# Performance work log

Hardware: AMD Instinct MI355X
Metric: run time of the kernel (lower is better)

The kernel has to match this reference:

```python
"""Conditioned hybrid decoder layer with parallel head groups (Hymba-style).

Per layer (pre-RMSNorm, adaLN shift/scale/gate from a per-sequence condition c):
  x += 1/2 * gate1 * SwiGLU_1(mod(norm(x)))                    (macaron half-step FFN)
  h  = mod(norm(x)); one input projection -> column groups for
       [SWA-GQA q | k | v | MLA q-latent | MLA kv-latent | MLA rope-key]
       group A: sliding-window (128) GQA with per-head sinks + shared T5 rel-pos bias
       group B: multi-head latent attention (low-rank q / kv, decoupled rotary key)
  x += gate2 * W_o [A_out ; B_out]                             (concat over head groups)
  x += 1/2 * gate3 * SwiGLU_2(mod(norm(x)))                    (macaron half-step FFN)
final RMSNorm.
Inputs: x (BATCH, SEQ, D_MODEL) f32, c (BATCH, D_MODEL) f32, weights.
Output: (BATCH, SEQ, D_MODEL).
"""
import math
import jax, jax.numpy as jnp
from jax import lax
import numpy as np

D_MODEL = 1024
BATCH = 8
SEQ = 2048
DEPTH = 1

EPS = 1e-6
D_FF = 2816
FFN_RES_WEIGHT = 0.5
N_MOD = 9

SWA_HEADS = 8
SWA_KV_HEADS = 2
SWA_HEAD_DIM = 64
SWA_GROUP = SWA_HEADS // SWA_KV_HEADS
WINDOW = 128

MLA_HEADS = 4
MLA_Q_RANK = 256
MLA_KV_RANK = 128
MLA_NOPE = 128
MLA_ROPE = 64
MLA_V = 128
ROPE_THETA = 10000.0
Q_BLOCK = 128

NUM_BUCKETS = 32
MAX_DISTANCE = 128

IN_SPLITS = (SWA_HEADS * SWA_HEAD_DIM, SWA_KV_HEADS * SWA_HEAD_DIM, SWA_KV_HEADS * SWA_HEAD_DIM,
             MLA_Q_RANK, MLA_KV_RANK, MLA_ROPE)
D_IN = sum(IN_SPLITS)
MIX_OUT = SWA_HEADS * SWA_HEAD_DIM + MLA_HEADS * MLA_V


def rms_norm(x, g):
    xf = x.astype(jnp.float32)
    y = xf * lax.rsqrt(jnp.mean(xf * xf, axis=-1, keepdims=True) + EPS)
    return (y * g.astype(jnp.float32)).astype(x.dtype)


def modulate(h, shift, scale):
    return h * (1 + scale[:, None, :]) + shift[:, None, :]


def swiglu(h, w_gate, w_up, w_down):
    return (jax.nn.silu(h @ w_gate) * (h @ w_up)) @ w_down


def t5_bucket(dist):
    """Causal T5 bucket of non-negative distance q_pos - k_pos."""
    max_exact = NUM_BUCKETS // 2
    n = jnp.maximum(dist, 0)
    nf = jnp.maximum(n, 1).astype(jnp.float32)
    large = max_exact + (jnp.log(nf / max_exact) / math.log(MAX_DISTANCE / max_exact)
                         * (NUM_BUCKETS - max_exact)).astype(jnp.int32)
    large = jnp.minimum(large, NUM_BUCKETS - 1)
    return jnp.where(n < max_exact, n, large)


def rope_tables(seq, dim):
    inv = ROPE_THETA ** (-jnp.arange(0, dim, 2, dtype=jnp.float32) / dim)
    ang = jnp.arange(seq, dtype=jnp.float32)[:, None] * inv[None, :]
    return jnp.cos(ang), jnp.sin(ang)


def apply_rope(x, cos, sin):
    c = cos[None, :, None, :].astype(x.dtype)
    s = sin[None, :, None, :].astype(x.dtype)
    x1, x2 = jnp.split(x, 2, axis=-1)
    return jnp.concatenate([x1 * c - x2 * s, x2 * c + x1 * s], axis=-1)


def sliding_window_gqa(q, k, v, sinks, rel_bias):
    """q: (B,S,HQ,Dh); k,v: (B,S,HKV,Dh); banded blocks of WINDOW queries x 2*WINDOW keys."""
    B, S = q.shape[0], q.shape[1]
    nb = S // WINDOW
    qb = q.reshape(B, nb, WINDOW, SWA_KV_HEADS, SWA_GROUP, SWA_HEAD_DIM)
    kb = k.reshape(B, nb, WINDOW, SWA_KV_HEADS, SWA_HEAD_DIM)
    vb = v.reshape(B, nb, WINDOW, SWA_KV_HEADS, SWA_HEAD_DIM)
    pad_k = jnp.zeros_like(kb[:, :1])
    kk = jnp.concatenate([jnp.concatenate([pad_k, kb[:, :-1]], axis=1), kb], axis=2)
    vv = jnp.concatenate([jnp.concatenate([jnp.zeros_like(vb[:, :1]), vb[:, :-1]], axis=1), vb], axis=2)

    s = jnp.einsum('bnqhgd,bnkhd->bnhgqk', qb, kk).astype(jnp.float32) * (SWA_HEAD_DIM ** -0.5)

    qi = jnp.arange(WINDOW)[:, None]
    kj = jnp.arange(2 * WINDOW)[None, :]
    dist = qi + WINDOW - kj
    band = (dist >= 0) & (dist < WINDOW)
    blk = jnp.arange(nb)[:, None]
    key_ok = (blk > 0) | (jnp.arange(2 * WINDOW)[None, :] >= WINDOW)
    valid = band[None, :, :] & key_ok[:, None, :]

    bias = rel_bias.astype(jnp.float32)[t5_bucket(dist)]
    bias = bias.transpose(2, 0, 1).reshape(SWA_KV_HEADS, SWA_GROUP, WINDOW, 2 * WINDOW)
    s = jnp.where(valid[None, :, None, None], s + bias[None, None], -jnp.inf)

    sink = jnp.broadcast_to(sinks.astype(jnp.float32).reshape(1, 1, SWA_KV_HEADS, SWA_GROUP, 1, 1),
                            s.shape[:-1] + (1,))
    p = jax.nn.softmax(jnp.concatenate([s, sink], axis=-1), axis=-1)[..., :-1]
    o = jnp.einsum('bnhgqk,bnkhd->bnqhgd', p.astype(vv.dtype), vv)
    return o.reshape(B, S, SWA_HEADS * SWA_HEAD_DIM)


def mla_attention(q_lat, kv_lat, k_rope, q_norm, kv_norm, w_uq, w_ukv):
    """q_lat: (B,S,Rq); kv_lat: (B,S,Rkv); k_rope: (B,S,ROPE) shared over heads."""
    B, S = q_lat.shape[0], q_lat.shape[1]
    cos, sin = rope_tables(S, MLA_ROPE)
    q = (rms_norm(q_lat, q_norm) @ w_uq).reshape(B, S, MLA_HEADS, MLA_NOPE + MLA_ROPE)
    q_nope, q_rope = q[..., :MLA_NOPE], apply_rope(q[..., MLA_NOPE:], cos, sin)
    kv = (rms_norm(kv_lat, kv_norm) @ w_ukv).reshape(B, S, MLA_HEADS, MLA_NOPE + MLA_V)
    k_nope, v = kv[..., :MLA_NOPE], kv[..., MLA_NOPE:]
    k_r = apply_rope(k_rope[:, :, None, :], cos, sin)[:, :, 0, :]
    scale = (MLA_NOPE + MLA_ROPE) ** -0.5

    nb = S // Q_BLOCK
    qn = q_nope.reshape(B, nb, Q_BLOCK, MLA_HEADS, MLA_NOPE).transpose(1, 0, 2, 3, 4)
    qr = q_rope.reshape(B, nb, Q_BLOCK, MLA_HEADS, MLA_ROPE).transpose(1, 0, 2, 3, 4)
    kpos = jnp.arange(S)

    def one_block(args):
        qn_b, qr_b, i = args
        s = (jnp.einsum('bqhd,bkhd->bhqk', qn_b, k_nope)
             + jnp.einsum('bqhd,bkd->bhqk', qr_b, k_r)).astype(jnp.float32) * scale
        qpos = i * Q_BLOCK + jnp.arange(Q_BLOCK)
        s = jnp.where(kpos[None, :] <= qpos[:, None], s, -jnp.inf)
        p = jax.nn.softmax(s, axis=-1).astype(v.dtype)
        return jnp.einsum('bhqk,bkhd->bqhd', p, v)

    o = lax.map(one_block, (qn, qr, jnp.arange(nb)))
    return o.transpose(1, 0, 2, 3, 4).reshape(B, S, MLA_HEADS * MLA_V)


def token_mixing(h, w_in, q_norm, kv_norm, w_uq, w_ukv, sinks, w_o, rel_bias):
    B, S = h.shape[0], h.shape[1]
    proj = h @ w_in
    idx = np.cumsum(IN_SPLITS)[:-1].tolist()
    q_a, k_a, v_a, q_lat, kv_lat, k_rope = jnp.split(proj, idx, axis=-1)
    out_a = sliding_window_gqa(q_a.reshape(B, S, SWA_HEADS, SWA_HEAD_DIM),
                               k_a.reshape(B, S, SWA_KV_HEADS, SWA_HEAD_DIM),
                               v_a.reshape(B, S, SWA_KV_HEADS, SWA_HEAD_DIM),
                               sinks, rel_bias)
    out_b = mla_attention(q_lat, kv_lat, k_rope, q_norm, kv_norm, w_uq, w_ukv)
    return jnp.concatenate([out_a, out_b], axis=-1) @ w_o


def setup_inputs(seed: int = 0) -> dict:
    key = jax.random.key(seed)
    ks = jax.random.split(key, 24)
    L, D = DEPTH, D_MODEL

    def w(k, shape, fan_in):
        return jax.random.normal(k, shape, jnp.float32) * fan_in ** -0.5

    def gain(k, shape):
        return 1.0 + 0.05 * jax.random.normal(k, shape, jnp.float32)

    return {
        "x": jax.random.normal(ks[0], (BATCH, SEQ, D), jnp.float32),
        "c": jax.random.normal(ks[1], (BATCH, D), jnp.float32),
        "w_mod": w(ks[2], (L, D, N_MOD * D), D) * 0.5,
        "b_mod": 0.02 * jax.random.normal(ks[3], (L, N_MOD * D), jnp.float32),
        "norm_ffn1": gain(ks[4], (L, D)),
        "ffn1_gate": w(ks[5], (L, D, D_FF), D),
        "ffn1_up": w(ks[6], (L, D, D_FF), D),
        "ffn1_down": w(ks[7], (L, D_FF, D), D_FF),
        "norm_mix": gain(ks[8], (L, D)),
        "w_in": w(ks[9], (L, D, D_IN), D),
        "q_norm": gain(ks[10], (L, MLA_Q_RANK)),
        "kv_norm": gain(ks[11], (L, MLA_KV_RANK)),
        "w_uq": w(ks[12], (L, MLA_Q_RANK, MLA_HEADS * (MLA_NOPE + MLA_ROPE)), MLA_Q_RANK),
        "w_ukv": w(ks[13], (L, MLA_KV_RANK, MLA_HEADS * (MLA_NOPE + MLA_V)), MLA_KV_RANK),
        "sinks": 0.5 * jax.random.normal(ks[14], (L, SWA_HEADS), jnp.float32),
        "w_o": w(ks[15], (L, MIX_OUT, D), MIX_OUT),
        "norm_ffn2": gain(ks[16], (L, D)),
        "ffn2_gate": w(ks[17], (L, D, D_FF), D),
        "ffn2_up": w(ks[18], (L, D, D_FF), D),
        "ffn2_down": w(ks[19], (L, D_FF, D), D_FF),
        "rel_bias": 0.5 * jax.random.normal(ks[20], (NUM_BUCKETS, SWA_HEADS), jnp.float32),
        "norm_final": gain(ks[21], (D,)),
    }


def reference(x, c, w_mod, b_mod, norm_ffn1, ffn1_gate, ffn1_up, ffn1_down, norm_mix, w_in,
              q_norm, kv_norm, w_uq, w_ukv, sinks, w_o, norm_ffn2, ffn2_gate, ffn2_up, ffn2_down,
              rel_bias, norm_final):
    c_act = jax.nn.silu(c)
    for l in range(DEPTH):
        mod = c_act @ w_mod[l] + b_mod[l]
        sh1, sc1, g1, sh2, sc2, g2, sh3, sc3, g3 = jnp.split(mod, N_MOD, axis=-1)

        h = modulate(rms_norm(x, norm_ffn1[l]), sh1, sc1)
        x = x + FFN_RES_WEIGHT * g1[:, None, :] * swiglu(h, ffn1_gate[l], ffn1_up[l], ffn1_down[l])

        h = modulate(rms_norm(x, norm_mix[l]), sh2, sc2)
        x = x + g2[:, None, :] * token_mixing(h, w_in[l], q_norm[l], kv_norm[l], w_uq[l], w_ukv[l],
                                              sinks[l], w_o[l], rel_bias)

        h = modulate(rms_norm(x, norm_ffn2[l]), sh3, sc3)
        x = x + FFN_RES_WEIGHT * g3[:, None, :] * swiglu(h, ffn2_gate[l], ffn2_up[l], ffn2_down[l])
    return rms_norm(x, norm_final)
```

## Files before the change

kernel.hip:

```cpp
#include <hip/hip_runtime.h>
#include <cstdio>
#include <cstdint>

namespace pg8 {
#define PG8_LAS __attribute__((address_space(3)))
typedef unsigned short bf16_t;
typedef short bf16x8 __attribute__((ext_vector_type(8)));
typedef float f32x4 __attribute__((ext_vector_type(4)));
typedef unsigned u32x4 __attribute__((ext_vector_type(4)));
constexpr int BM = 256, BK = 64, HALF = 128, HTB = HALF * BK * 2  , STAGE_BYTES = 8 * HTB, NXCD = 8, WGM = 8;

__host__ __device__ __forceinline__ int lds_byte(int r, int c) { const int st = (r >> 4) * 2 + (c >> 5), rr = r & 15, cc = c & 31, ob = rr * 64 + cc * 2; return st * 1024 + (ob ^ (((ob >> 9) & 1) << 5)); }
__host__ __device__ __forceinline__ void stage_rc(int b, int& R, int& C) { const int st = b / 1024, sb = b % 1024, swz = sb ^ (((sb >> 9) & 1) << 5); R = (st >> 1) * 16 + swz / 64; C = (st & 1) * 32 + (swz % 64) / 2; }
__host__ __device__ __forceinline__ int perm32(int rho) { const int n = rho >> 4, i = rho & 15; return 8 * (i >> 2) + 4 * n + (i & 3); }

struct Unit { int pm, pn; };
struct Gemm { const bf16_t* A; const bf16_t* Bt; int M, N, K; };

struct StaticOrder {
    int nM, nN, nwg, G, c;
    __host__ __device__ void init(int M, int N, int G_, int c_) { nM = M / BM; nN = N / BM; nwg = nM * nN; G = G_; c = c_; }
    __host__ __device__ bool next(int i, Unit& u) const {
        const long L = (long)i * G + c; if (L >= nwg) return false;
        int wgid = (int)L; { const int q = nwg / NXCD, r = nwg % NXCD, xcd = wgid % NXCD, off = wgid / NXCD; wgid = (xcd < r ? xcd * (q + 1) : r * (q + 1) + (xcd - r) * q) + off; }
        const int nig = WGM * nN, gid = wgid / nig, fm = gid * WGM, gsz = (nM - fm) < WGM ? (nM - fm) : WGM;
        u.pm = fm + ((wgid % nig) % gsz); u.pn = (wgid % nig) / gsz; return true;
    }
    __device__ __forceinline__ void a_ready(const Unit&) const {}
    __device__ __forceinline__ void done(const Unit&) const {}
};

__device__ __forceinline__ unsigned cvt_pk_bf16(float lo, float hi) { unsigned r; asm volatile("v_cvt_pk_bf16_f32 %0, %1, %2" : "=v"(r) : "v"(lo), "v"(hi)); return r; }

struct EpiBf16 {
    static constexpr bool PERM = true, AFTER_DRAIN = false;
    bf16_t* O; int ldc;
    __device__ __forceinline__ void operator()(const f32x4 (&acc)[2][2][4][2], const Unit& u, int wr, int wc, int fr, int fq) const {
        const int row0 = u.pm * BM + wr * 64 + fr; const int col0 = u.pn * BM + wc * 32 + 8 * fq;
#pragma unroll
        for (int ai = 0; ai < 2; ++ai)
#pragma unroll
            for (int m = 0; m < 4; ++m) { bf16_t* rowp = O + (size_t)(row0 + ai * HALF + m * 16) * ldc + col0;
#pragma unroll
                for (int bj = 0; bj < 2; ++bj) { const f32x4 v0 = acc[ai][bj][m][0], v1 = acc[ai][bj][m][1];
                    u32x4 w; w.x = cvt_pk_bf16(v0[0], v0[1]); w.y = cvt_pk_bf16(v0[2], v0[3]); w.z = cvt_pk_bf16(v1[0], v1[1]); w.w = cvt_pk_bf16(v1[2], v1[3]);
                    *(u32x4*)(rowp + bj * HALF) = w; } }
    }
};
__device__ __forceinline__ float silu_f(float x) { return x * __builtin_amdgcn_rcpf(1.0f + __expf(-x)); }
struct EpiSwiglu {
    static constexpr bool PERM = true, AFTER_DRAIN = false;
    bf16_t* O; int ldc;
    __device__ __forceinline__ void operator()(const f32x4 (&acc)[2][2][4][2], const Unit& u, int wr, int wc, int fr, int fq) const {
        const int row0 = u.pm * BM + wr * 64 + fr; const int col0 = u.pn * HALF + wc * 32 + 8 * fq;
#pragma unroll
        for (int ai = 0; ai < 2; ++ai)
#pragma unroll
            for (int m = 0; m < 4; ++m) { bf16_t* rowp = O + (size_t)(row0 + ai * HALF + m * 16) * ldc + col0;
                const f32x4 g0 = acc[ai][0][m][0], g1 = acc[ai][0][m][1], u0 = acc[ai][1][m][0], u1 = acc[ai][1][m][1];
                float a[8];
#pragma unroll
                for (int j = 0; j < 4; ++j) { a[j] = silu_f(g0[j]) * u0[j]; a[4 + j] = silu_f(g1[j]) * u1[j]; }
                u32x4 w; w.x = cvt_pk_bf16(a[0], a[1]); w.y = cvt_pk_bf16(a[2], a[3]); w.z = cvt_pk_bf16(a[4], a[5]); w.w = cvt_pk_bf16(a[6], a[7]);
                *(u32x4*)rowp = w; }
    }
};
struct EpiResid {
    static constexpr bool PERM = false, AFTER_DRAIN = false;
    const float* base; float* out; const float* gate; float coef;
    __device__ __forceinline__ void operator()(const f32x4 (&acc)[2][2][4][2], const Unit& u, int wr, int wc, int fr, int fq) const {
        const int row0 = u.pm * BM + wr * 64 + fr; const int col0 = u.pn * BM + wc * 32 + 4 * fq;
        const float* grow = gate + (size_t)(u.pm >> 3) * 9216 + col0;
#pragma unroll
        for (int bj = 0; bj < 2; ++bj)
#pragma unroll
            for (int n = 0; n < 2; ++n) { const f32x4 gv = *(const f32x4*)(grow + bj * HALF + n * 16) * coef;
#pragma unroll
                for (int ai = 0; ai < 2; ++ai)
#pragma unroll
                    for (int m = 0; m < 4; ++m) { const size_t off = (size_t)(row0 + ai * HALF + m * 16) * 1024 + col0 + bj * HALF + n * 16;
                        const f32x4 bs = *(const f32x4*)(base + off); *(f32x4*)(out + off) = bs + gv * acc[ai][bj][m][n]; } }
    }
};
struct EpiQRope {
    static constexpr bool PERM = true, AFTER_DRAIN = false;
    bf16_t* O; int ldc; const float* cs; float qscale;
    __device__ __forceinline__ void operator()(const f32x4 (&acc)[2][2][4][2], const Unit& u, int wr, int wc, int fr, int fq) const {
        const int row0 = u.pm * BM + wr * 64 + fr;
#pragma unroll
        for (int bj = 0; bj < 2; ++bj) { const int col0 = u.pn * BM + bj * HALF + wc * 32 + 8 * fq; const int off = col0 % 192; const bool rope = off >= 128; const int g = rope ? ((off - 128) >> 3) : 0;
#pragma unroll
            for (int ai = 0; ai < 2; ++ai)
#pragma unroll
                for (int m = 0; m < 4; ++m) { const int row = row0 + ai * HALF + m * 16; f32x4 v0 = acc[ai][bj][m][0], v1 = acc[ai][bj][m][1];
                    const float* c = cs + ((size_t)(row & 2047) * 32 + 4 * g) * 2; f32x4 c01 = *(const f32x4*)c, c23 = *(const f32x4*)(c + 4);
                    if (!rope) { c01 = (f32x4){1.f, 0.f, 1.f, 0.f}; c23 = c01; }
                    const float co[4] = {c01[0], c01[2], c23[0], c23[2]}, si[4] = {c01[1], c01[3], c23[1], c23[3]};
#pragma unroll
                    for (int j = 0; j < 4; ++j) { const float x1 = v0[j], x2 = v1[j]; v0[j] = (x1 * co[j] - x2 * si[j]) * qscale; v1[j] = (x2 * co[j] + x1 * si[j]) * qscale; }
                    u32x4 w; w.x = cvt_pk_bf16(v0[0], v0[1]); w.y = cvt_pk_bf16(v0[2], v0[3]); w.z = cvt_pk_bf16(v1[0], v1[1]); w.w = cvt_pk_bf16(v1[2], v1[3]);
                    *(u32x4*)(O + (size_t)row * ldc + col0) = w;
                    asm volatile("" ::: "memory"); } }
    }
};

template <class Epi, class Sched, bool ALIGN_EPI = false, bool SP2 = false>
__device__ __forceinline__ void gemm_phase(PG8_LAS unsigned char* lds, const Gemm g, const Sched& S, const Epi& E) {
    const int tid = threadIdx.x, wid = __builtin_amdgcn_readfirstlane(tid >> 6), lane = tid & 63, wr = wid >> 2, wc = wid & 3, fr = lane & 15, fq = lane >> 4;
    int Kop = g.K; asm volatile("" : "+s"(Kop));
    const int K = Kop, nt = K / BK;
    unsigned voffA[2], voffB[2];
#pragma unroll
    for (int i = 0; i < 2; ++i) { int R, C; stage_rc(tid * 16 + i * 8192, R, C); const int Rb = Epi::PERM ? ((R & ~31) + perm32(R & 31)) : R;
        voffA[i] = (unsigned)(R * K + C) * 2u; voffB[i] = (unsigned)(Rb * K + C) * 2u; }
    const size_t kstep = (size_t)(BK * 2);
    const size_t hstep = (size_t)HALF * K * 2;
    const size_t tstep = 2 * hstep;
    const unsigned ldsw = (unsigned)wid * 1024u;
    const int aoff = lds_byte(wr * 64 + fr, fq * 8), boff = lds_byte(wc * 32 + fr, fq * 8);
#define PG8_SA(b, h) (((b) * 2 + (h)) * HTB)
#define PG8_SB(b, h) ((4 + (b) * 2 + (h)) * HTB)
#define PG8_STAGE(bufoff, gbase, voff) do { _Pragma("unroll") for (int _i = 0; _i < 2; ++_i) \
        __builtin_amdgcn_global_load_lds((const unsigned*)((const char*)(gbase) + (voff)[_i]), (PG8_LAS unsigned*)(lds + (bufoff) + ldsw + _i * 8192), 16, 0, 0); } while (0)
#define PG8_LDA(dst, b, h) do { _Pragma("unroll") for (int m = 0; m < 4; ++m) _Pragma("unroll") for (int k = 0; k < 2; ++k) dst[m][k] = *(const PG8_LAS bf16x8*)(lds + PG8_SA(b, h) + aoff + m * 2048 + k * 1024); } while (0)
#define PG8_LDB(dst, b, h) do { _Pragma("unroll") for (int n = 0; n < 2; ++n) _Pragma("unroll") for (int k = 0; k < 2; ++k) dst[n][k] = *(const PG8_LAS bf16x8*)(lds + PG8_SB(b, h) + boff + n * 2048 + k * 1024); } while (0)
#define PG8_MMA(ai, bj, At, Bt) do { __builtin_amdgcn_s_setprio(1); _Pragma("unroll") for (int m = 0; m < 4; ++m) _Pragma("unroll") for (int n = 0; n < 2; ++n) _Pragma("unroll") for (int k = 0; k < 2; ++k) \
        acc[ai][bj][m][n] = __builtin_amdgcn_mfma_f32_16x16x32_bf16(Bt[n][k], At[m][k], acc[ai][bj][m][n], 0, 0, 0); __builtin_amdgcn_s_setprio(0); } while (0)
#define PG8_WAIT_V(n) asm volatile("s_waitcnt vmcnt(" #n ")" ::: "memory")
#define PG8_WAIT_L(n) asm volatile("s_waitcnt lgkmcnt(" #n ")" ::: "memory")
#define PG8_BAR __builtin_amdgcn_s_barrier()
#define PG8_SCHED __builtin_amdgcn_sched_barrier(0)
    Unit cur, nxt; int ui = 0;
    if (!S.next(0, cur)) return;
    f32x4 acc[2][2][4][2];
#pragma unroll
    for (int a = 0; a < 2; ++a)
#pragma unroll
        for (int b = 0; b < 2; ++b)
#pragma unroll
            for (int m = 0; m < 4; ++m)
#pragma unroll
                for (int n = 0; n < 2; ++n) acc[a][b][m][n] = (f32x4){0.f, 0.f, 0.f, 0.f};
    bf16x8 At[4][2], B0[2][2], B1[2][2];
    const char* cA = (const char*)g.A + (size_t)cur.pm * tstep; const char* cB = (const char*)g.Bt + (size_t)cur.pn * tstep;
    S.a_ready(cur);
    if constexpr (SP2) {
        PG8_STAGE(PG8_SB(0, 0), cB, voffB); PG8_STAGE(PG8_SB(0, 1), cB + hstep, voffB); PG8_STAGE(PG8_SA(0, 0), cA, voffA); PG8_STAGE(PG8_SA(0, 1), cA + hstep, voffA);
        if (wr == 1) PG8_BAR;
        PG8_WAIT_V(2); PG8_BAR;
        PG8_STAGE(PG8_SB(1, 0), cB + kstep, voffB); PG8_STAGE(PG8_SA(1, 0), cA + kstep, voffA); PG8_STAGE(PG8_SB(1, 1), cB + hstep + kstep, voffB);
        PG8_WAIT_V(6); PG8_BAR;
    } else {
        PG8_STAGE(PG8_SB(0, 0), cB, voffB); PG8_STAGE(PG8_SA(0, 0), cA, voffA); PG8_STAGE(PG8_SB(0, 1), cB + hstep, voffB); PG8_STAGE(PG8_SA(0, 1), cA + hstep, voffA);
        if (wr == 1) PG8_BAR;
        PG8_WAIT_V(4); PG8_BAR;
        PG8_STAGE(PG8_SB(1, 0), cB + kstep, voffB); PG8_STAGE(PG8_SA(1, 0), cA + kstep, voffA); PG8_STAGE(PG8_SB(1, 1), cB + hstep + kstep, voffB);
        PG8_WAIT_V(6); PG8_BAR;
    }
    for (;;) {
        const bool has_next = S.next(ui + 1, nxt);
        const char* nA = has_next ? (const char*)g.A + (size_t)nxt.pm * tstep : cA; const char* nB = has_next ? (const char*)g.Bt + (size_t)nxt.pn * tstep : cB;
        for (int t = 0; t < nt; t += 2) {
            const bool last = (t == nt - 2);
            const char* a1 = cA + (size_t)(t + 1) * kstep;
            const char* a2 = last ? nA : cA + (size_t)(t + 2) * kstep; const char* b2 = last ? nB : cB + (size_t)(t + 2) * kstep;
            const char* a3 = a2 + kstep; const char* b3 = b2 + kstep;
            if (last && has_next) S.a_ready(nxt);
            if constexpr (SP2) {
            PG8_LDB(B0, 0, 0); PG8_LDB(B1, 0, 1); PG8_SCHED; PG8_LDA(At, 0, 0); PG8_STAGE(PG8_SA(1, 1), a1 + hstep, voffA);
            PG8_WAIT_V(8); PG8_WAIT_L(0); PG8_BAR; PG8_MMA(0, 0, At, B0); PG8_MMA(0, 1, At, B1); PG8_BAR; PG8_SCHED;
            PG8_LDA(At, 0, 1); PG8_STAGE(PG8_SB(0, 0), b2, voffB); PG8_STAGE(PG8_SB(0, 1), b2 + hstep, voffB); PG8_STAGE(PG8_SA(0, 0), a2, voffA);
            PG8_WAIT_V(8); PG8_WAIT_L(0); PG8_BAR; PG8_MMA(1, 0, At, B0); PG8_MMA(1, 1, At, B1); PG8_BAR; PG8_SCHED;
            PG8_LDB(B0, 1, 0); PG8_LDB(B1, 1, 1); PG8_SCHED; PG8_LDA(At, 1, 0); PG8_STAGE(PG8_SA(0, 1), a2 + hstep, voffA);
            PG8_WAIT_V(8); PG8_WAIT_L(0); PG8_BAR; PG8_MMA(0, 0, At, B0); PG8_MMA(0, 1, At, B1); PG8_BAR; PG8_SCHED;
            PG8_LDA(At, 1, 1); PG8_STAGE(PG8_SB(1, 0), b3, voffB); PG8_STAGE(PG8_SB(1, 1), b3 + hstep, voffB); PG8_STAGE(PG8_SA(1, 0), a3, voffA);
            PG8_WAIT_V(8); PG8_WAIT_L(0); PG8_BAR; PG8_MMA(1, 0, At, B0); PG8_MMA(1, 1, At, B1); PG8_BAR; PG8_SCHED;
            } else {
            PG8_LDB(B0, 0, 0); PG8_SCHED; PG8_LDA(At, 0, 0); PG8_STAGE(PG8_SA(1, 1), a1 + hstep, voffA);
            PG8_WAIT_L(8); PG8_BAR; PG8_WAIT_L(0); PG8_MMA(0, 0, At, B0); PG8_BAR; PG8_SCHED;
            PG8_LDB(B1, 0, 1); PG8_STAGE(PG8_SB(0, 0), b2, voffB);
            PG8_BAR; PG8_WAIT_L(0); PG8_MMA(0, 1, At, B1); PG8_BAR;
            PG8_LDA(At, 0, 1); PG8_STAGE(PG8_SA(0, 0), a2, voffA);
            PG8_BAR; PG8_WAIT_L(0); PG8_MMA(1, 0, At, B0); PG8_BAR; PG8_SCHED;
            PG8_STAGE(PG8_SB(0, 1), b2 + hstep, voffB);
            PG8_WAIT_V(6); PG8_BAR; PG8_MMA(1, 1, At, B1); PG8_BAR;
            PG8_LDB(B0, 1, 0); PG8_SCHED; PG8_LDA(At, 1, 0); PG8_STAGE(PG8_SA(0, 1), a2 + hstep, voffA);
            PG8_WAIT_L(8); PG8_BAR; PG8_WAIT_L(0); PG8_MMA(0, 0, At, B0); PG8_BAR; PG8_SCHED;
            PG8_LDB(B1, 1, 1); PG8_STAGE(PG8_SB(1, 0), b3, voffB);
            PG8_BAR; PG8_WAIT_L(0); PG8_MMA(0, 1, At, B1); PG8_BAR;
            PG8_LDA(At, 1, 1); PG8_STAGE(PG8_SA(1, 0), a3, voffA);
            PG8_BAR; PG8_WAIT_L(0); PG8_MMA(1, 0, At, B0); PG8_BAR; PG8_SCHED;
            PG8_STAGE(PG8_SB(1, 1), b3 + hstep, voffB);
            PG8_WAIT_V(6); PG8_BAR; PG8_MMA(1, 1, At, B1); PG8_BAR;
            }
        }
        if constexpr (ALIGN_EPI) { if (wr == 0) PG8_BAR; }
        E(acc, cur, wr, wc, fr, fq); S.done(cur);
        if (!has_next) break;
#pragma unroll
        for (int a = 0; a < 2; ++a)
#pragma unroll
            for (int b = 0; b < 2; ++b)
#pragma unroll
                for (int m = 0; m < 4; ++m)
#pragma unroll
                    for (int n = 0; n < 2; ++n) acc[a][b][m][n] = (f32x4){0.f, 0.f, 0.f, 0.f};
        cur = nxt; cA = nA; cB = nB; ++ui;
        if constexpr (ALIGN_EPI) { if (wr == 1) PG8_BAR; }
    }
    PG8_WAIT_V(0);
    if constexpr (!ALIGN_EPI) { if (wr == 0) PG8_BAR; }
    PG8_BAR;
#undef PG8_SA
#undef PG8_SB
#undef PG8_STAGE
#undef PG8_LDA
#undef PG8_LDB
#undef PG8_MMA
#undef PG8_WAIT_V
#undef PG8_WAIT_L
#undef PG8_BAR
#undef PG8_SCHED
}
}

namespace att {
#define ATT_LAS __attribute__((address_space(3)))
typedef unsigned short bf16_t;
typedef short bf16x8 __attribute__((ext_vector_type(8)));
typedef short s16x4 __attribute__((ext_vector_type(4)));
typedef float f32x16 __attribute__((ext_vector_type(16)));
typedef unsigned u32x4 __attribute__((ext_vector_type(4)));
#define ATT_SBAR() __builtin_amdgcn_sched_barrier(0)
__device__ __forceinline__ int crow(int r, int hi) { return (r & 3) + 8 * (r >> 2) + 4 * hi; }
__device__ __forceinline__ unsigned cvtpk(float lo, float hi) { unsigned r; asm volatile("v_cvt_pk_bf16_f32 %0, %1, %2" : "=v"(r) : "v"(lo), "v"(hi)); return r; }
template <int D> __device__ __forceinline__ int kswz(int row, int chunk) { return row * (D * 2) + ((chunk * 16) ^ ((row & 7) << 4)); }
template <int NCB> __device__ __forceinline__ int v_st(int k, int c) { const int kk = (k & ~0xC) | ((k & 4) << 1) | ((k & 8) >> 1); return ((kk >> 3) * NCB + (c >> 5)) * 512 + ((kk & 7) * 32 + (c & 31)) * 2; }
__device__ __forceinline__ int v_rd_base(int lane) { return ((lane & 3) << 3) | (((lane >> 2) & 3) << 6) | (((lane >> 4) & 1) << 5) | (((lane >> 5) & 1) << 8); }

template <int DN, int DR, int DV, bool SWA>
struct Body {
    static constexpr int KN_B = 64 * DN * 2, KR_B = 64 * DR * 2, V_B = 64 * DV * 2, K_B = KN_B + KR_B, BUF_B = K_B + V_B;
    static constexpr int NCB = DV / 32, GS = NCB * 512;
    static constexpr int NQ = (DN + DR) / 16;
    static constexpr int NCH_KN = 64 * DN / 8 / 512, NCH_KR = (DR > 0) ? 1 : 0, NCH_V = 64 * DV / 8 / 512;
    static constexpr int OFF_SCR = 2 * BUF_B, OFF_BIAS = OFF_SCR + 8 * 256, LDS_TOTAL = OFF_BIAS + 384 * 4;
    static_assert(DR == 0 || DR == 64, "rope dims");

    struct Stage { bf16x8 kn[NCH_KN]; bf16x8 kr[NCH_KR ? NCH_KR : 1]; bf16x8 v[NCH_V]; };

    __device__ static __forceinline__ void stage_load(Stage& S, const bf16_t* KN, int knp, const bf16_t* KR, int krp, const bf16_t* V, int vp, int kb, int tid) {
#pragma unroll
        for (int i = 0; i < NCH_KN; ++i) { const int ci = tid + 512 * i, row = ci / (DN / 8), ch = ci % (DN / 8); S.kn[i] = *(const bf16x8*)(KN + (size_t)(kb + row) * knp + ch * 8); }
        if constexpr (DR > 0) { const int row = tid >> 3, ch = tid & 7; S.kr[0] = *(const bf16x8*)(KR + (size_t)(kb + row) * krp + ch * 8); }
#pragma unroll
        for (int i = 0; i < NCH_V; ++i) { const int ci = tid + 512 * i, row = ci / (DV / 8), ch = ci % (DV / 8); S.v[i] = *(const bf16x8*)(V + (size_t)(kb + row) * vp + ch * 8); }
    }
    __device__ static __forceinline__ void stage_write(const Stage& S, ATT_LAS char* lds, int cur, int tid) {
        ATT_LAS char* kbuf = lds + 2 * V_B + cur * K_B; ATT_LAS char* vbuf = lds + cur * V_B;
#pragma unroll
        for (int i = 0; i < NCH_KN; ++i) { const int ci = tid + 512 * i, row = ci / (DN / 8), ch = ci % (DN / 8); *(ATT_LAS bf16x8*)(kbuf + kswz<DN>(row, ch)) = S.kn[i]; }
        if constexpr (DR > 0) { const int row = tid >> 3, ch = tid & 7; *(ATT_LAS bf16x8*)(kbuf + KN_B + kswz<64>(row, ch)) = S.kr[0]; }
#pragma unroll
        for (int i = 0; i < NCH_V; ++i) { const int ci = tid + 512 * i, row = ci / (DV / 8), ch = ci % (DV / 8); *(ATT_LAS bf16x8*)(vbuf + v_st<NCB>(row, ch * 8)) = S.v[i]; }
    }
    template <int D> __device__ static __forceinline__ void qk_acc(f32x16& p0, f32x16& p1, const ATT_LAS char* Kt, int r32, int hi, const bf16x8* qr) {
        const ATT_LAS char* kb[4];
#pragma unroll
        for (int dd = 0; dd < 4; ++dd) kb[dd] = Kt + kswz<D>(r32, 2 * dd + hi);
#pragma unroll
        for (int d0 = 0; d0 < D / 16; ++d0) { const ATT_LAS char* a = kb[d0 & 3] + (d0 >> 2) * 128;
            const bf16x8 b0 = *(const ATT_LAS bf16x8*)a; const bf16x8 b1 = *(const ATT_LAS bf16x8*)(a + 32 * D * 2);
            p0 = __builtin_amdgcn_mfma_f32_32x32x16_bf16(b0, qr[d0], p0, 0, 0, 0);
            p1 = __builtin_amdgcn_mfma_f32_32x32x16_bf16(b1, qr[d0], p1, 0, 0, 0); }
    }
    template <int VOFF> __device__ static __forceinline__ void pv_tile(f32x16* o, int vaddr, bf16x8 pa0, bf16x8 pa1, bf16x8 pa2, bf16x8 pa3) {
#define ATT_TRRD(dst, off) asm volatile("ds_read_b64_tr_b16 %0, %1 offset:%2" : "=&v"(dst) : "v"(vaddr), "i"(off) : "memory")
#pragma unroll
        for (int d0 = 0; d0 < NCB; ++d0) { s16x4 l0, l1, l2, l3, h0, h1, h2, h3; const int b_ = VOFF + d0 * 512;
            ATT_TRRD(l0, b_); ATT_TRRD(h0, b_ + GS); ATT_TRRD(l1, b_ + 2 * GS); ATT_TRRD(h1, b_ + 3 * GS); ATT_TRRD(l2, b_ + 4 * GS); ATT_TRRD(h2, b_ + 5 * GS); ATT_TRRD(l3, b_ + 6 * GS); ATT_TRRD(h3, b_ + 7 * GS);
            asm volatile("s_waitcnt lgkmcnt(0)" ::: "memory"); ATT_SBAR();
            o[d0] = __builtin_amdgcn_mfma_f32_32x32x16_bf16(pa0, (bf16x8){l0[0], l0[1], l0[2], l0[3], h0[0], h0[1], h0[2], h0[3]}, o[d0], 0, 0, 0);
            o[d0] = __builtin_amdgcn_mfma_f32_32x32x16_bf16(pa1, (bf16x8){l1[0], l1[1], l1[2], l1[3], h1[0], h1[1], h1[2], h1[3]}, o[d0], 0, 0, 0);
            o[d0] = __builtin_amdgcn_mfma_f32_32x32x16_bf16(pa2, (bf16x8){l2[0], l2[1], l2[2], l2[3], h2[0], h2[1], h2[2], h2[3]}, o[d0], 0, 0, 0);
            o[d0] = __builtin_amdgcn_mfma_f32_32x32x16_bf16(pa3, (bf16x8){l3[0], l3[1], l3[2], l3[3], h3[0], h3[1], h3[2], h3[3]}, o[d0], 0, 0, 0); }
#undef ATT_TRRD
    }

    struct State { bf16x8 qr[NQ]; f32x16 o[NCB]; float m, l; };

    template <int CUR> __device__ static __forceinline__ void tile(State& st, ATT_LAS char* lds, int ldsaddr, int r32, int hi, int wid, int dq, unsigned W, bool needmask, float scl) {
        const ATT_LAS char* buf = lds + 2 * V_B + CUR * K_B;
        f32x16 p0 = {}, p1 = {};
        qk_acc<DN>(p0, p1, buf, r32, hi, st.qr);
        if constexpr (DR > 0) qk_acc<DR>(p0, p1, buf + KN_B, r32, hi, st.qr + DN / 16);
        if constexpr (SWA) {
            const ATT_LAS float* tl = (const ATT_LAS float*)(lds + OFF_BIAS) + (256 - dq);
#pragma unroll
            for (int r = 0; r < 16; ++r) { const int c = (r & 3) + 8 * (r >> 2); p0[r] = fmaf(p0[r], scl, tl[c]); p1[r] = fmaf(p1[r], scl, tl[c + 32]); }
        }
        if (needmask) { const float NEG = -__builtin_inff();
#pragma unroll
            for (int r = 0; r < 16; ++r) { const int c = (r & 3) + 8 * (r >> 2);
                if ((unsigned)(dq - c) >= W) p0[r] = NEG;
                if ((unsigned)(dq - c - 32) >= W) p1[r] = NEG; } }
        float pmax = p0[0];
#pragma unroll
        for (int r = 1; r < 16; ++r) pmax = fmaxf(pmax, p0[r]);
#pragma unroll
        for (int r = 0; r < 16; ++r) pmax = fmaxf(pmax, p1[r]);
        { auto rr = __builtin_amdgcn_permlane32_swap(__float_as_uint(pmax), __float_as_uint(pmax), false, false); pmax = fmaxf(__uint_as_float(rr[0]), __uint_as_float(rr[1])); }
        const float mn = fmaxf(st.m, pmax); const float alpha = __builtin_amdgcn_exp2f(st.m - mn); st.m = mn;
        float ps = 0.f;
#pragma unroll
        for (int r = 0; r < 16; ++r) { p0[r] = __builtin_amdgcn_exp2f(p0[r] - mn); p1[r] = __builtin_amdgcn_exp2f(p1[r] - mn); ps += p0[r] + p1[r]; }
        { auto rr = __builtin_amdgcn_permlane32_swap(__float_as_uint(ps), __float_as_uint(ps), false, false); ps = __uint_as_float(rr[0]) + __uint_as_float(rr[1]); }
        st.l = st.l * alpha + ps;
        bf16x8 pa0, pa1, pa2, pa3;
#define ATT_PK4(P, B_, OUT) do { unsigned a0 = cvtpk(P[B_ + 0], P[B_ + 1]), a1 = cvtpk(P[B_ + 2], P[B_ + 3]); unsigned b0 = cvtpk(P[B_ + 4], P[B_ + 5]), b1 = cvtpk(P[B_ + 6], P[B_ + 7]); \
        auto r0 = __builtin_amdgcn_permlane32_swap(a0, b0, false, false); auto r1 = __builtin_amdgcn_permlane32_swap(a1, b1, false, false); \
        u32x4 w = {r0[0], r1[0], r0[1], r1[1]}; OUT = *reinterpret_cast<bf16x8*>(&w); } while (0)
        ATT_PK4(p0, 0, pa0); ATT_PK4(p0, 8, pa1); ATT_PK4(p1, 0, pa2); ATT_PK4(p1, 8, pa3);
#undef ATT_PK4
        if (__any(alpha < 1.f)) { ATT_LAS float* al = (ATT_LAS float*)(lds + OFF_SCR) + wid * 64;
            if (hi == 0) al[r32] = alpha;
            asm volatile("s_waitcnt lgkmcnt(0)" ::: "memory");
#pragma unroll
            for (int r = 0; r < 16; ++r) { const float a = al[crow(r, hi)];
#pragma unroll
                for (int d0 = 0; d0 < NCB; ++d0) st.o[d0][r] *= a; }
            asm volatile("s_waitcnt lgkmcnt(0)" ::: "memory"); }
        ATT_SBAR();
        pv_tile<CUR * V_B>(st.o, ldsaddr, pa0, pa1, pa2, pa3);
    }

    __device__ static __forceinline__ void unit(ATT_LAS char* lds, const bf16_t* Qrow, int qpitch, const bf16_t* KN, int knp, const bf16_t* KR, int krp, const bf16_t* V, int vp,
                                                bf16_t* Orow, int opitch, int r0, int kb0, int NT, unsigned W, float scl, float sinkl2) {
        const int tid = threadIdx.x, lane = tid & 63, r32 = lane & 31, hi = lane >> 5; const int wid = __builtin_amdgcn_readfirstlane(tid >> 6);
        const int ldsaddr = (int)(unsigned)(uintptr_t)lds + v_rd_base(lane);
        State st;
#pragma unroll
        for (int d0 = 0; d0 < NQ; ++d0) st.qr[d0] = *(const bf16x8*)(Qrow + (size_t)r32 * qpitch + d0 * 16 + hi * 8);
#pragma unroll
        for (int d0 = 0; d0 < NCB; ++d0) st.o[d0] = f32x16{};
        st.m = -1e30f; st.l = 0.f;
        Stage sg;
        stage_load(sg, KN, knp, KR, krp, V, vp, kb0, tid);
        stage_write(sg, lds, 0, tid);
        __syncthreads();
        const int rowpos = r0 + r32;
#define ATT_STEP(CUR, t) do { const int kb_ = kb0 + 64 * (t); const bool more_ = (t) + 1 < NT; \
        if (more_) stage_load(sg, KN, knp, KR, krp, V, vp, kb_ + 64, tid); \
        const bool act_ = (kb_ <= r0 + 31) && ((long)kb_ + 63 >= (long)r0 - (long)(W - 1u)); \
        if (act_) { const bool nm_ = SWA || (kb_ + 63 > r0); tile<CUR>(st, lds, ldsaddr, r32, hi, wid, rowpos - kb_ - 4 * hi, W, nm_, scl); } \
        if (more_) stage_write(sg, lds, (CUR) ^ 1, tid); \
        __syncthreads(); } while (0)
        int t = 0;
        for (; t + 1 < NT; t += 2) { ATT_STEP(0, t); ATT_STEP(1, t + 1); }
        if (t < NT) { ATT_STEP(0, t); }
#undef ATT_STEP
        if constexpr (SWA) st.l += __builtin_amdgcn_exp2f(sinkl2 - st.m);
        ATT_LAS float* li = (ATT_LAS float*)(lds + OFF_SCR) + wid * 64 + 32;
        if (hi == 0) li[r32] = st.l;
        asm volatile("s_waitcnt lgkmcnt(0)" ::: "memory");
        float rli[16];
#pragma unroll
        for (int r = 0; r < 16; ++r) rli[r] = __builtin_amdgcn_rcpf(li[crow(r, hi)]);
#pragma unroll
        for (int r = 0; r < 16; ++r) { const int orow = crow(r, hi);
#pragma unroll
            for (int d0 = 0; d0 < NCB; ++d0) { const float v = st.o[d0][r] * rli[r]; const float vn = __shfl_xor(v, 1);
                if ((r32 & 1) == 0) *(unsigned*)(Orow + (size_t)orow * opitch + d0 * 32 + r32) = cvtpk(v, vn); } }
        __syncthreads();
    }
};
}

constexpr int D_MODEL = 1024, BATCH = 8, SEQ = 2048, M = BATCH * SEQ, D_FF = 2816, N_MOD = 9;
constexpr int D_IN = 1216, D_IN_PAD = 1280;
constexpr float EPS = 1e-6f;
constexpr float L2E = 1.4426950408889634f;
constexpr int NWAVES = 8;

constexpr size_t MiB = 1u << 20;
constexpr size_t WS_CTL = 0;
constexpr size_t WS_MOD = 1 * MiB;
constexpr size_t WS_ROPE = 2 * MiB;
constexpr size_t WS_W1GU = 4 * MiB;
constexpr size_t WS_W1D = 15 * MiB;
constexpr size_t WS_W2GU = 21 * MiB;
constexpr size_t WS_W2D = 32 * MiB;
constexpr size_t WS_WIN = 38 * MiB;
constexpr size_t WS_WO = 41 * MiB;
constexpr size_t WS_WUQ = 43 * MiB;
constexpr size_t WS_WUKV = 44 * MiB;
constexpr size_t WS_H = 46 * MiB;
constexpr size_t WS_ACT = 78 * MiB;
constexpr size_t WS_PROJ = 78 * MiB;
constexpr size_t WS_Q = 118 * MiB;
constexpr size_t WS_KV = 142 * MiB;
constexpr size_t WS_MIX = 174 * MiB;
constexpr size_t WS_QN = 206 * MiB;
constexpr size_t WS_KVN = 214 * MiB;
constexpr size_t WS_KR = 218 * MiB;
constexpr size_t WS_END = 220 * MiB;

constexpr int LDS_BYTES = 147456;

typedef unsigned short bf16;
typedef float f32x4 __attribute__((ext_vector_type(4)));
typedef unsigned v4u __attribute__((ext_vector_type(4)));
typedef short bf16x8 __attribute__((ext_vector_type(8)));
#define LAS __attribute__((address_space(3)))

__device__ __forceinline__ unsigned f2bf(float f) { unsigned u = __builtin_bit_cast(unsigned, f); return (u + 0x7fffu + ((u >> 16) & 1u)) >> 16; }
__device__ __forceinline__ unsigned pk2(float lo, float hi) { return f2bf(lo) | (f2bf(hi) << 16); }
__device__ __forceinline__ float bf2f(unsigned short h) { return __builtin_bit_cast(float, (unsigned)h << 16); }
__device__ __forceinline__ float wave_sum(float v) {
#pragma unroll
    for (int o = 1; o < 64; o <<= 1) v += __shfl_xor(v, o);
    return v;
}

typedef __attribute__((address_space(1))) unsigned gu32;
#define RLX_AGENT __ATOMIC_RELAXED, __HIP_MEMORY_SCOPE_AGENT
#define XB_TMO      128
#define XB_XCNT(j)  (256  + 64 * (j))
#define XB_XSUB(j)  (1280 + 64 * (j))
#define XB_XGEN(j)  (2304 + 64 * (j))
#define XB_TOP      3328
#define XB_TOPGEN   3392
#define XCD_BAR_WORDS 3456
#define XB_SPIN_CAP (1u << 18)

__device__ __forceinline__ unsigned xb_ld(unsigned* p)              { return __hip_atomic_load(p, __ATOMIC_RELAXED, __HIP_MEMORY_SCOPE_AGENT); }
__device__ __forceinline__ unsigned xb_add(unsigned* p, unsigned v) { return __hip_atomic_fetch_add(p, v, __ATOMIC_RELAXED, __HIP_MEMORY_SCOPE_AGENT); }
__device__ __forceinline__ unsigned xb_xcc_id() { return (unsigned)__builtin_amdgcn_s_getreg((3 << 11) | 20) & 0xFu; }
#define XB_SPIN(cond, bar) do { unsigned _sp = 0; while (cond) { __builtin_amdgcn_s_sleep(1); \
    if ((++_sp & 255u) == 0u) { if (xb_ld(&(bar)[XB_TMO])) break; if (_sp > XB_SPIN_CAP) { atomicAdd(&(bar)[XB_TMO], 1u); break; } } } } while (0)

struct XcdBarrier {
    unsigned* bar; unsigned x;
    volatile LAS unsigned* st;
};

__device__ __forceinline__ XcdBarrier xcd_barrier_post(unsigned* bar, volatile LAS unsigned* st) {
    XcdBarrier b; b.bar = bar; b.x = xb_xcc_id(); b.st = st;
    if (threadIdx.x == 0) (void)xb_add(&bar[XB_XCNT(b.x)], 1u);
    return b;
}
__device__ __forceinline__ void xcd_barrier_complete(unsigned* bar, unsigned x, unsigned& nloc, unsigned& nx) {
    const unsigned G = gridDim.x * gridDim.y * gridDim.z;
    unsigned sum, cnt, mine, sp = 0u;
    for (;;) {
        sum = 0u; cnt = 0u; mine = 0u;
#pragma unroll
        for (unsigned j = 0; j < 16; ++j) { const unsigned c = xb_ld(&bar[XB_XCNT(j)]); sum += c; cnt += (c > 0u) ? 1u : 0u; mine = (j == x) ? c : mine; }
        if (sum == G) break;
        __builtin_amdgcn_s_sleep(1);
        if ((++sp & 255u) == 0u) { if (xb_ld(&bar[XB_TMO])) break; if (sp > XB_SPIN_CAP) { atomicAdd(&bar[XB_TMO], 1u); break; } }
    }
    nloc = mine > 0u ? mine : 1u; nx = cnt > 0u ? cnt : 1u;
}

__device__ __forceinline__ void xcd_barrier(const XcdBarrier& b) {
    asm volatile("s_waitcnt vmcnt(0)" ::: "memory");
    __syncthreads();
    if (threadIdx.x == 0) {
        unsigned* bar = b.bar;
        __builtin_amdgcn_s_waitcnt(0);
        unsigned nloc = b.st[0], nx = b.st[1];
        if (nloc == 0u) { xcd_barrier_complete(bar, b.x, nloc, nx); b.st[0] = nloc; b.st[1] = nx; }
        const unsigned old = xb_add(&bar[XB_XSUB(b.x)], 1u);
        const unsigned gen = old / nloc;
        if (old + 1u == (gen + 1u) * nloc) {
            __builtin_amdgcn_fence(__ATOMIC_RELEASE, "agent");
            asm volatile("s_waitcnt vmcnt(0)" ::: "memory");
            const unsigned og = xb_add(&bar[XB_TOP], 1u);
            const unsigned tg = og / nx;
            if (og + 1u == (tg + 1u) * nx) xb_add(&bar[XB_TOPGEN], 1u);
            else XB_SPIN(xb_ld(&bar[XB_TOPGEN]) == tg, bar);
            __builtin_amdgcn_fence(__ATOMIC_ACQUIRE, "agent");
            xb_add(&bar[XB_XGEN(b.x)], 1u);
            asm volatile("s_waitcnt vmcnt(0)" ::: "memory");
        } else {
            XB_SPIN(xb_ld(&bar[XB_XGEN(b.x)]) == gen, bar);
            __builtin_amdgcn_fence(__ATOMIC_ACQUIRE, "agent");
            asm volatile("s_waitcnt vmcnt(0)" ::: "memory");
        }
    }
    __syncthreads();
}

struct Args {
    const float* in[22]; float* out; unsigned char* ws; int ph_lo, ph_hi;
};

template <class RowMap>
__device__ __forceinline__ void transpose_item(const float* W, int K, int N, bf16* WT, LAS float* scr, int item, int lane, RowMap rm) {
    const int nblk = N / 32, kb = item / nblk, nb = item % nblk, k0 = 64 * kb, n0 = 32 * nb;
#pragma unroll 8
    for (int i = 0; i < 32; ++i) { const int kk = 2 * i + (lane >> 5); scr[kk * 33 + (lane & 31)] = W[(size_t)(k0 + kk) * N + n0 + (lane & 31)]; }
    asm volatile("s_waitcnt lgkmcnt(0)" ::: "memory");
    const int c = lane & 7;
#pragma unroll
    for (int j = 0; j < 4; ++j) { const int n = (lane >> 3) + 8 * j; const LAS float* s = scr + (8 * c) * 33 + n;
        v4u o; o.x = pk2(s[0 * 33], s[1 * 33]); o.y = pk2(s[2 * 33], s[3 * 33]); o.z = pk2(s[4 * 33], s[5 * 33]); o.w = pk2(s[6 * 33], s[7 * 33]);
        *(v4u*)(WT + (size_t)rm(n0 + n) * K + k0 + 8 * c) = o; }
    asm volatile("s_waitcnt lgkmcnt(0)" ::: "memory");
}
struct RmId { __device__ __forceinline__ int operator()(int n) const { return n; } };
struct RmGU { int sel; __device__ __forceinline__ int operator()(int n) const { return (n >> 7) * 256 + sel * 128 + (n & 127); } };
struct RmUq { __device__ __forceinline__ int operator()(int n) const { const int h = n / 192, off = n % 192; if (off < 128) return n; int i = off - 128; int pos;
        if (i < 32) pos = 8 * (i >> 2) + (i & 3); else { i -= 32; pos = 8 * (i >> 2) + 4 + (i & 3); } return 192 * h + 128 + pos; } };

__device__ __forceinline__ int t5_bucket(int dist) {
    if (dist < 16) return dist;
    const float v = __logf((float)dist * (1.0f / 16.0f)) * (16.0f / 2.0794415416798357f);
    int b = 16 + (int)v; return b > 31 ? 31 : b;
}

__global__ void __launch_bounds__(NWAVES * 64, 2) fwd_kernel(Args args) {
    extern __shared__ __attribute__((aligned(16))) unsigned char lds_raw[];
    LAS unsigned char* lds = (LAS unsigned char*)lds_raw;
    const int tid = threadIdx.x, lane = tid & 63, wave = __builtin_amdgcn_readfirstlane(tid >> 6);
    const int G = gridDim.x, bx = blockIdx.x;
    const int vcu = (G % 8 == 0) ? (bx % 8) * (G / 8) + bx / 8 : bx;
    const int gw = vcu * NWAVES + wave, NGW = G * NWAVES;
    unsigned char* ws = args.ws;
    const float* x_in = args.in[0]; const float* c_in = args.in[1]; const float* w_mod = args.in[2]; const float* b_mod = args.in[3];
    const float* norm_ffn1 = args.in[4]; const float* ffn1_gate = args.in[5]; const float* ffn1_up = args.in[6]; const float* ffn1_down = args.in[7];
    const float* norm_mix = args.in[8]; const float* w_in = args.in[9]; const float* q_norm = args.in[10]; const float* kv_norm = args.in[11];
    const float* w_uq = args.in[12]; const float* w_ukv = args.in[13]; const float* sinks = args.in[14]; const float* w_o = args.in[15];
    const float* norm_ffn2 = args.in[16]; const float* ffn2_gate = args.in[17]; const float* ffn2_up = args.in[18]; const float* ffn2_down = args.in[19];
    const float* rel_bias = args.in[20]; const float* norm_final = args.in[21];
    float* X = args.out;
    float* MOD = (float*)(ws + WS_MOD); float* ROPE = (float*)(ws + WS_ROPE);
    bf16* W1GU = (bf16*)(ws + WS_W1GU); bf16* W1D = (bf16*)(ws + WS_W1D); bf16* W2GU = (bf16*)(ws + WS_W2GU); bf16* W2D = (bf16*)(ws + WS_W2D);
    bf16* WIN = (bf16*)(ws + WS_WIN); bf16* WO = (bf16*)(ws + WS_WO); bf16* WUQ = (bf16*)(ws + WS_WUQ); bf16* WUKV = (bf16*)(ws + WS_WUKV);
    bf16* H = (bf16*)(ws + WS_H); bf16* ACT = (bf16*)(ws + WS_ACT); bf16* PROJ = (bf16*)(ws + WS_PROJ); bf16* Qb = (bf16*)(ws + WS_Q);
    bf16* KV = (bf16*)(ws + WS_KV); bf16* MIX = (bf16*)(ws + WS_MIX); bf16* QN = (bf16*)(ws + WS_QN); bf16* KVN = (bf16*)(ws + WS_KVN); bf16* KR = (bf16*)(ws + WS_KR);

    volatile LAS unsigned* MISC = (volatile LAS unsigned*)(lds + 131072 + 320);
    for (int u = tid; u < (LDS_BYTES - 131072) / 4; u += NWAVES * 64) ((LAS unsigned*)(lds + 131072))[u] = 0u;
    __syncthreads();
    XcdBarrier bar = xcd_barrier_post((unsigned*)(ws + WS_CTL) + 4096, MISC + 8);
    const int lo = args.ph_lo, hi = args.ph_hi;
#ifndef PH_MASK
#define PH_MASK 0xFFFFFFFFu
#endif
#define IN(k) (((PH_MASK >> (k)) & 1u) && lo <= (k) && (k) < hi)
#ifndef PROBE_DBL
#define PROBE_DBL 0u
#endif
#ifndef PROBE_SYNCS
#define PROBE_SYNCS 0
#endif
#define PHASE(k) for (int rep_ = 0; rep_ < (IN(k) ? 1 + (int)((PROBE_DBL >> (k)) & 1u) : 0); ++rep_)
#define SEAM(k) do { if (IN(k) && IN((k) + 1)) xcd_barrier(bar); } while (0)

    PHASE(0) {
        for (int u = bx; u < (N_MOD * D_MODEL) / 64; u += G) {
            LAS float* sact = (LAS float*)lds;
            LAS float* part = (LAS float*)(lds + 32768);
            for (int i = tid; i < BATCH * D_MODEL; i += NWAVES * 64) { const float v = c_in[i]; sact[i] = v / (1.0f + __expf(-v)); }
            __syncthreads();
            const int n = 64 * u + lane; float acc[8];
#pragma unroll
            for (int b = 0; b < 8; ++b) acc[b] = 0.f;
            const float* wp = w_mod + (size_t)(128 * wave) * (N_MOD * D_MODEL) + n;
#pragma unroll 8
            for (int k = 0; k < 128; ++k) { const float wv = wp[(size_t)k * (N_MOD * D_MODEL)];
#pragma unroll
                for (int b = 0; b < 8; ++b) acc[b] = fmaf(sact[b * 1024 + 128 * wave + k], wv, acc[b]); }
#pragma unroll
            for (int b = 0; b < 8; ++b) part[(wave * 8 + b) * 64 + lane] = acc[b];
            __syncthreads();
            { const int b = tid >> 6; float s = 0.f;
#pragma unroll
              for (int w = 0; w < 8; ++w) s += part[(w * 8 + b) * 64 + lane];
              MOD[(size_t)b * (N_MOD * D_MODEL) + n] = s + b_mod[n]; }
            __syncthreads();
        }
        for (int idx = bx * (NWAVES * 64) + tid; idx < SEQ * 32; idx += G * NWAVES * 64) { const int p = idx >> 5, i = idx & 31;
            const float inv = powf(10000.0f, -(float)(2 * i) / 64.0f); const float ang = (float)p * inv;
            ROPE[2 * idx] = cosf(ang); ROPE[2 * idx + 1] = sinf(ang); }
        LAS float* scr = (LAS float*)(lds + wave * 16384);
        constexpr int I_GU = (D_MODEL / 64) * (D_FF / 32), I_D = (D_FF / 64) * (D_MODEL / 32), I_IN = (D_MODEL / 64) * (D_IN / 32), I_O = (D_MODEL / 64) * (D_MODEL / 32),
                      I_UQ = (256 / 64) * (768 / 32), I_UKV = (128 / 64) * (1024 / 32);
        constexpr int NITEMS = 4 * I_GU + 2 * I_D + I_IN + I_O + I_UQ + I_UKV;
        for (int it = gw; it < NITEMS; it += NGW) {
            int r = it;
            if (r < I_GU) { transpose_item(ffn1_gate, D_MODEL, D_FF, W1GU, scr, r, lane, RmGU{0}); continue; } r -= I_GU;
            if (r < I_GU) { transpose_item(ffn1_up, D_MODEL, D_FF, W1GU, scr, r, lane, RmGU{1}); continue; } r -= I_GU;
            if (r < I_GU) { transpose_item(ffn2_gate, D_MODEL, D_FF, W2GU, scr, r, lane, RmGU{0}); continue; } r -= I_GU;
            if (r < I_GU) { transpose_item(ffn2_up, D_MODEL, D_FF, W2GU, scr, r, lane, RmGU{1}); continue; } r -= I_GU;
            if (r < I_D) { transpose_item(ffn1_down, D_FF, D_MODEL, W1D, scr, r, lane, RmId{}); continue; } r -= I_D;
            if (r < I_D) { transpose_item(ffn2_down, D_FF, D_MODEL, W2D, scr, r, lane, RmId{}); continue; } r -= I_D;
            if (r < I_IN) { transpose_item(w_in, D_MODEL, D_IN, WIN, scr, r, lane, RmId{}); continue; } r -= I_IN;
            if (r < I_O) { transpose_item(w_o, D_MODEL, D_MODEL, WO, scr, r, lane, RmId{}); continue; } r -= I_O;
            if (r < I_UQ) { transpose_item(w_uq, 256, 768, WUQ, scr, r, lane, RmUq{}); continue; } r -= I_UQ;
            transpose_item(w_ukv, 128, 1024, WUKV, scr, r, lane, RmId{});
        }
        for (int i = bx * (NWAVES * 64) + tid; i < (D_IN_PAD - D_IN) * D_MODEL / 8; i += G * NWAVES * 64) ((v4u*)(WIN + (size_t)D_IN * D_MODEL))[i] = (v4u){0u, 0u, 0u, 0u};
    }
    SEAM(0);
    for (int es_ = 0; es_ < PROBE_SYNCS; ++es_) xcd_barrier(bar);

    auto modnorm = [&](const float* src, const float* gain, int chunk) {
        for (int r8 = gw; r8 < M / 8; r8 += NGW) {
            const int row0 = r8 * 8, b = row0 / SEQ;
            const float* shp = MOD + (size_t)b * (N_MOD * D_MODEL) + (size_t)chunk * D_MODEL; const float* scp = shp + D_MODEL;
            f32x4 gg[4], sh[4];
#pragma unroll
            for (int j = 0; j < 4; ++j) { const f32x4 g = ((const f32x4*)gain)[lane + 64 * j], sc = ((const f32x4*)scp)[lane + 64 * j]; gg[j] = g * (1.0f + sc); sh[j] = ((const f32x4*)shp)[lane + 64 * j]; }
            for (int rr = 0; rr < 8; ++rr) { const int row = row0 + rr;
                const f32x4* xr = (const f32x4*)(src + (size_t)row * D_MODEL) + lane;
                f32x4 v[4]; float s = 0.f;
#pragma unroll
                for (int j = 0; j < 4; ++j) { v[j] = xr[64 * j]; s += (v[j].x * v[j].x + v[j].y * v[j].y) + (v[j].z * v[j].z + v[j].w * v[j].w); }
                const float rstd = 1.0f / sqrtf(wave_sum(s) * (1.0f / D_MODEL) + EPS);
                unsigned long long* o8 = (unsigned long long*)(H + (size_t)row * D_MODEL) + lane;
#pragma unroll
                for (int j = 0; j < 4; ++j) { const f32x4 y = v[j] * rstd * gg[j] + sh[j];
                    o8[64 * j] = (unsigned long long)pk2(y.x, y.y) | ((unsigned long long)pk2(y.z, y.w) << 32); } }
        }
    };

    PHASE(1) modnorm(x_in, norm_ffn1, 0);
    SEAM(1);
    PHASE(2) { pg8::Gemm g{H, W1GU, M, 2 * D_FF, D_MODEL}; pg8::StaticOrder S; S.init(M, 2 * D_FF, G, bx); pg8::EpiSwiglu E{ACT, D_FF};
        pg8::gemm_phase<pg8::EpiSwiglu, pg8::StaticOrder, true, true>(lds, g, S, E); }
    SEAM(2);
    PHASE(3) { pg8::Gemm g{ACT, W1D, M, D_MODEL, D_FF}; pg8::StaticOrder S; S.init(M, D_MODEL, G, bx); pg8::EpiResid E{x_in, X, MOD + 2 * D_MODEL, 0.5f};
        pg8::gemm_phase<pg8::EpiResid, pg8::StaticOrder, true, true>(lds, g, S, E); }
    SEAM(3);
    PHASE(4) modnorm(X, norm_mix, 3);
    SEAM(4);
    PHASE(5) { pg8::Gemm g{H, WIN, M, D_IN_PAD, D_MODEL}; pg8::StaticOrder S; S.init(M, D_IN_PAD, G, bx); pg8::EpiBf16 E{PROJ, D_IN_PAD};
        pg8::gemm_phase<pg8::EpiBf16, pg8::StaticOrder, true, true>(lds, g, S, E); }
    SEAM(5);
    PHASE(6) {
        const f32x4 qg = ((const f32x4*)q_norm)[lane]; const float kg0 = kv_norm[2 * lane], kg1 = kv_norm[2 * lane + 1];
        for (int row = gw; row < M; row += NGW) {
            const bf16* pr = PROJ + (size_t)row * D_IN_PAD;
            const unsigned long long qraw = ((const unsigned long long*)(pr + 768))[lane]; const unsigned kraw = ((const unsigned*)(pr + 1024))[lane]; const unsigned short rraw = pr[1152 + lane];
            const float q0 = bf2f((unsigned short)qraw), q1 = bf2f((unsigned short)(qraw >> 16)), q2 = bf2f((unsigned short)(qraw >> 32)), q3 = bf2f((unsigned short)(qraw >> 48));
            const float k0 = bf2f((unsigned short)kraw), k1 = bf2f((unsigned short)(kraw >> 16)); const float xr = bf2f(rraw);
            const float qs = wave_sum((q0 * q0 + q1 * q1) + (q2 * q2 + q3 * q3)), ks = wave_sum(k0 * k0 + k1 * k1);
            const float qr = 1.0f / sqrtf(qs * (1.0f / 256.0f) + EPS), kr = 1.0f / sqrtf(ks * (1.0f / 128.0f) + EPS);
            ((unsigned long long*)(QN + (size_t)row * 256))[lane] = (unsigned long long)pk2(q0 * qr * qg.x, q1 * qr * qg.y) | ((unsigned long long)pk2(q2 * qr * qg.z, q3 * qr * qg.w) << 32);
            ((unsigned*)(KVN + (size_t)row * 128))[lane] = pk2(k0 * kr * kg0, k1 * kr * kg1);
            const float other = __shfl_xor(xr, 32); const int i = lane & 31; const int pos = row & (SEQ - 1);
            const float co = ROPE[(pos * 32 + i) * 2], si = ROPE[(pos * 32 + i) * 2 + 1];
            const float y = (lane < 32) ? (xr * co - other * si) : (xr * co + other * si);
            const int dst = 8 * (i >> 2) + (i & 3) + ((lane < 32) ? 0 : 4);
            KR[(size_t)row * 64 + dst] = (bf16)f2bf(y);
        }
    }
    SEAM(6);
    PHASE(7) {
#ifndef NO_QG
        { pg8::Gemm g{QN, WUQ, M, 768, 256}; pg8::StaticOrder S; S.init(M, 768, G, bx); pg8::EpiQRope E{Qb, 768, ROPE, 0.07216878364870322f * L2E};
          pg8::gemm_phase<pg8::EpiQRope, pg8::StaticOrder, true, true>(lds, g, S, E); }
#endif
#ifndef NO_KVG
        { pg8::Gemm g{KVN, WUKV, M, 1024, 128}; pg8::StaticOrder S; S.init(M, 1024, G, bx); pg8::EpiBf16 E{KV, 1024};
          pg8::gemm_phase<pg8::EpiBf16, pg8::StaticOrder, true, true>(lds, g, S, E); }
#endif
    }
    SEAM(7);
    PHASE(8) {
        LAS char* alds = (LAS char*)lds;
        {
            typedef att::Body<128, 64, 128, false> B;
            static_assert(B::LDS_TOTAL <= LDS_BYTES, "MLA LDS");
            for (int u = vcu; u < BATCH * 4 * 8; u += G) { const int bh = u >> 3, y = 7 - (u & 7), b = bh >> 2, h = bh & 3;
                const int r0 = (wave < 4) ? (128 * y + 32 * wave) : (128 * (15 - y) + 32 * (wave - 4));
                const size_t rb = (size_t)b * SEQ;
                B::unit(alds, Qb + (rb + r0) * 768 + 192 * h, 768, KV + rb * 1024 + 256 * h, 1024, KR + rb * 64, 64, KV + rb * 1024 + 256 * h + 128, 1024,
                        MIX + (rb + r0) * 1024 + 512 + 128 * h, 1024, r0, 0, 32 - 2 * y, 0x7fffffffu, 1.0f, 0.f); }
        }
        {
            typedef att::Body<64, 0, 64, true> B;
            static_assert(B::LDS_TOTAL <= LDS_BYTES, "SWA LDS");
            for (int u = vcu; u < BATCH * 8 * 8; u += G) { const int bh = u >> 3, qb = u & 7, b = bh >> 3, h = bh & 7, gkv = h >> 2;
                LAS float* tb = (LAS float*)(alds + B::OFF_BIAS);
                if (tid < 384) { const int dist = 256 - tid; tb[tid] = (dist >= 0 && dist < 128) ? rel_bias[t5_bucket(dist) * 8 + h] * L2E : 0.f; }
                const int r0 = 256 * qb + 32 * wave; const int kb0 = qb == 0 ? 0 : 256 * qb - 128; const int NT = (256 * qb + 256 - kb0) / 64;
                const size_t rb = (size_t)b * SEQ;
                B::unit(alds, PROJ + (rb + r0) * D_IN_PAD + 64 * h, D_IN_PAD, PROJ + rb * D_IN_PAD + 512 + 64 * gkv, D_IN_PAD, nullptr, 0, PROJ + rb * D_IN_PAD + 640 + 64 * gkv, D_IN_PAD,
                        MIX + (rb + r0) * 1024 + 64 * h, 1024, r0, kb0, NT, 128u, 0.125f * L2E, sinks[h] * L2E); }
        }
    }
    SEAM(8);
    PHASE(9) { pg8::Gemm g{MIX, WO, M, D_MODEL, D_MODEL}; pg8::StaticOrder S; S.init(M, D_MODEL, G, bx); pg8::EpiResid E{X, X, MOD + 5 * D_MODEL, 1.0f};
        pg8::gemm_phase<pg8::EpiResid, pg8::StaticOrder, true, true>(lds, g, S, E); }
    SEAM(9);
    PHASE(10) modnorm(X, norm_ffn2, 6);
    SEAM(10);
    PHASE(11) { pg8::Gemm g{H, W2GU, M, 2 * D_FF, D_MODEL}; pg8::StaticOrder S; S.init(M, 2 * D_FF, G, bx); pg8::EpiSwiglu E{ACT, D_FF};
        pg8::gemm_phase<pg8::EpiSwiglu, pg8::StaticOrder, true, true>(lds, g, S, E); }
    SEAM(11);
    PHASE(12) { pg8::Gemm g{ACT, W2D, M, D_MODEL, D_FF}; pg8::StaticOrder S; S.init(M, D_MODEL, G, bx); pg8::EpiResid E{X, X, MOD + 8 * D_MODEL, 0.5f};
        pg8::gemm_phase<pg8::EpiResid, pg8::StaticOrder, true, true>(lds, g, S, E); }
    SEAM(12);
    PHASE(13) {
        f32x4 gg[4];
#pragma unroll
        for (int j = 0; j < 4; ++j) gg[j] = ((const f32x4*)norm_final)[lane + 64 * j];
        for (int row = gw; row < M; row += NGW) { f32x4* xr = (f32x4*)(X + (size_t)row * D_MODEL) + lane; f32x4 v[4]; float s = 0.f;
#pragma unroll
            for (int j = 0; j < 4; ++j) { v[j] = xr[64 * j]; s += (v[j].x * v[j].x + v[j].y * v[j].y) + (v[j].z * v[j].z + v[j].w * v[j].w); }
            const float rstd = 1.0f / sqrtf(wave_sum(s) * (1.0f / D_MODEL) + EPS);
#pragma unroll
            for (int j = 0; j < 4; ++j) xr[64 * j] = v[j] * rstd * gg[j]; }
    }
#undef IN
#undef SEAM
#undef PHASE
}

constexpr int N_PHASES = 14;

extern "C" void kernel_launch(void* const* d_in, const int* in_sizes, int n_in, void* d_out, int out_size, void* d_ws, size_t ws_size, hipStream_t stream) {
    static int grid = 0;
    if (grid == 0) {
        if (n_in != 22 || out_size != M * D_MODEL || ws_size < WS_END) { fprintf(stderr, "kernel_launch: unexpected shapes (n_in %d out %d ws %zu)\n", n_in, out_size, ws_size); grid = -1; return; }
        int dev = 0, cus = 0, per_cu = 0;
        hipGetDevice(&dev); hipDeviceGetAttribute(&cus, hipDeviceAttributeMultiprocessorCount, dev);
        if (hipFuncSetAttribute((const void*)fwd_kernel, hipFuncAttributeMaxDynamicSharedMemorySize, LDS_BYTES) != hipSuccess) { fprintf(stderr, "kernel_launch: hipFuncSetAttribute failed\n"); grid = -1; return; }
        if (hipOccupancyMaxActiveBlocksPerMultiprocessor(&per_cu, (const void*)fwd_kernel, NWAVES * 64, LDS_BYTES) != hipSuccess || per_cu < 1) { fprintf(stderr, "kernel_launch: occupancy query says %d\n", per_cu); grid = -1; return; }
        grid = cus;
    }
    if (grid < 0) return;
    if (hipMemsetAsync((char*)d_ws + WS_CTL, 0, 65536, stream) != hipSuccess) { fprintf(stderr, "kernel_launch: memset failed\n"); return; }
    Args a{};
    for (int i = 0; i < 22; ++i) a.in[i] = (const float*)d_in[i];
    a.out = (float*)d_out; a.ws = (unsigned char*)d_ws; a.ph_lo = 0; a.ph_hi = N_PHASES;
    void* kargs[] = {&a};
    hipError_t e = hipLaunchCooperativeKernel((const void*)fwd_kernel, dim3(grid), dim3(NWAVES * 64), kargs, LDS_BYTES, stream);
    if (e != hipSuccess) fprintf(stderr, "cooperative launch failed: %s (grid %d)\n", hipGetErrorString(e), grid);
}
```

Measured before the change: 938.0 us.

## Fold RMSNorm/modulation into GEMM epilogues and drop standalone norm phases

Result: no change. 919.8 us (-1.9%).

```diff
diff --git a/kernel.hip b/kernel.hip
--- a/kernel.hip
+++ b/kernel.hip
@@ -15,7 +15,7 @@
 __host__ __device__ __forceinline__ int perm32(int rho) { const int n = rho >> 4, i = rho & 15; return 8 * (i >> 2) + 4 * n + (i & 3); }
 
 struct Unit { int pm, pn; };
-struct Gemm { const bf16_t* A; const bf16_t* Bt; int M, N, K; };
+struct Gemm { const bf16_t* A; const bf16_t* Bt; int M, N, K, lda; };
 
 struct StaticOrder {
     int nM, nN, nwg, G, c;
@@ -32,32 +32,58 @@
 
 __device__ __forceinline__ unsigned cvt_pk_bf16(float lo, float hi) { unsigned r; asm volatile("v_cvt_pk_bf16_f32 %0, %1, %2" : "=v"(r) : "v"(lo), "v"(hi)); return r; }
 
-struct EpiBf16 {
+__device__ __forceinline__ float rstd16(const float* st, int row, float inv_n, float eps) {
+    const f32x4* p = (const f32x4*)(st + (size_t)row * 16); const f32x4 a = p[0], b = p[1], c = p[2], d = p[3];
+    const float s = ((a[0] + a[1]) + (a[2] + a[3])) + ((b[0] + b[1]) + (b[2] + b[3])) + ((c[0] + c[1]) + (c[2] + c[3])) + ((d[0] + d[1]) + (d[2] + d[3]));
+    return 1.0f / sqrtf(s * inv_n + eps);
+}
+__device__ __forceinline__ float rstd4(const float* st, int row, float inv_n, float eps) {
+    const f32x4 a = *(const f32x4*)(st + (size_t)row * 4); return 1.0f / sqrtf(((a[0] + a[1]) + (a[2] + a[3])) * inv_n + eps);
+}
+__device__ __forceinline__ float quad_sum(float s) { s += __shfl_xor(s, 16); s += __shfl_xor(s, 32); return s; }
+
+typedef float f32x2e __attribute__((ext_vector_type(2)));
+template <int NP> __device__ __forceinline__ void panel_rstd(const float* stat, int pm, float inv_n, PG8_LAS float* rsl) {
+    const int t = threadIdx.x, r = t >> 1, h = t & 1; const float* p = stat + (size_t)(pm * BM + r) * NP + h * (NP / 2); float s;
+    if constexpr (NP == 16) { const f32x4 a = *(const f32x4*)p, b = *(const f32x4*)(p + 4); s = ((a[0] + a[1]) + (a[2] + a[3])) + ((b[0] + b[1]) + (b[2] + b[3])); }
+    else { const f32x2e a = *(const f32x2e*)p; s = a[0] + a[1]; }
+    s += __shfl_xor(s, 1);
+    if (h == 0) rsl[r] = 1.0f / sqrtf(s * inv_n + 1e-6f);
+    asm volatile("s_waitcnt lgkmcnt(0)" ::: "memory"); __builtin_amdgcn_s_barrier(); asm volatile("" ::: "memory");
+}
+template <bool RS> struct EpiBf16 {
     static constexpr bool PERM = true, AFTER_DRAIN = false;
-    bf16_t* O; int ldc;
+    bf16_t* O; const float* stat; PG8_LAS float* rsl; int ldc; float inv_n;
     __device__ __forceinline__ void operator()(const f32x4 (&acc)[2][2][4][2], const Unit& u, int wr, int wc, int fr, int fq) const {
         const int row0 = u.pm * BM + wr * 64 + fr; const int col0 = u.pn * BM + wc * 32 + 8 * fq;
+        if constexpr (RS) panel_rstd<4>(stat, u.pm, inv_n, rsl);
 #pragma unroll
         for (int ai = 0; ai < 2; ++ai)
 #pragma unroll
-            for (int m = 0; m < 4; ++m) { bf16_t* rowp = O + (size_t)(row0 + ai * HALF + m * 16) * ldc + col0;
-#pragma unroll
-                for (int bj = 0; bj < 2; ++bj) { const f32x4 v0 = acc[ai][bj][m][0], v1 = acc[ai][bj][m][1];
+            for (int m = 0; m < 4; ++m) { const int row = row0 + ai * HALF + m * 16; bf16_t* rowp = O + (size_t)row * ldc + col0;
+                float rs = 1.0f; if constexpr (RS) rs = rsl[wr * 64 + fr + ai * HALF + m * 16];
+#pragma unroll
+                for (int bj = 0; bj < 2; ++bj) { const f32x4 v0 = acc[ai][bj][m][0] * rs, v1 = acc[ai][bj][m][1] * rs;
                     u32x4 w; w.x = cvt_pk_bf16(v0[0], v0[1]); w.y = cvt_pk_bf16(v0[2], v0[3]); w.z = cvt_pk_bf16(v1[0], v1[1]); w.w = cvt_pk_bf16(v1[2], v1[3]);
                     *(u32x4*)(rowp + bj * HALF) = w; } }
     }
 };
 __device__ __forceinline__ float silu_f(float x) { return x * __builtin_amdgcn_rcpf(1.0f + __expf(-x)); }
-struct EpiSwiglu {
+template <bool DEFER> struct EpiSwiglu {
     static constexpr bool PERM = true, AFTER_DRAIN = false;
-    bf16_t* O; int ldc;
+    bf16_t* O; const float* stat; const float* bias; PG8_LAS float* rsl; int ldc;
     __device__ __forceinline__ void operator()(const f32x4 (&acc)[2][2][4][2], const Unit& u, int wr, int wc, int fr, int fq) const {
         const int row0 = u.pm * BM + wr * 64 + fr; const int col0 = u.pn * HALF + wc * 32 + 8 * fq;
+        if constexpr (DEFER) panel_rstd<16>(stat, u.pm, 1.0f / 1024.0f, rsl);
+        f32x4 bg0 = {0.f, 0.f, 0.f, 0.f}, bg1 = bg0, bu0 = bg0, bu1 = bg0;
+        if constexpr (DEFER) { const float* bp = bias + (size_t)(u.pm >> 3) * (22 * 256) + u.pn * BM + wc * 32 + 8 * fq;
+            bg0 = *(const f32x4*)bp; bg1 = *(const f32x4*)(bp + 4); bu0 = *(const f32x4*)(bp + HALF); bu1 = *(const f32x4*)(bp + HALF + 4); }
 #pragma unroll
         for (int ai = 0; ai < 2; ++ai)
 #pragma unroll
-            for (int m = 0; m < 4; ++m) { bf16_t* rowp = O + (size_t)(row0 + ai * HALF + m * 16) * ldc + col0;
-                const f32x4 g0 = acc[ai][0][m][0], g1 = acc[ai][0][m][1], u0 = acc[ai][1][m][0], u1 = acc[ai][1][m][1];
+            for (int m = 0; m < 4; ++m) { const int row = row0 + ai * HALF + m * 16; bf16_t* rowp = O + (size_t)row * ldc + col0;
+                f32x4 g0 = acc[ai][0][m][0], g1 = acc[ai][0][m][1], u0 = acc[ai][1][m][0], u1 = acc[ai][1][m][1];
+                if constexpr (DEFER) { const float rs = rsl[wr * 64 + fr + ai * HALF + m * 16]; g0 = g0 * rs + bg0; g1 = g1 * rs + bg1; u0 = u0 * rs + bu0; u1 = u1 * rs + bu1; }
                 float a[8];
 #pragma unroll
                 for (int j = 0; j < 4; ++j) { a[j] = silu_f(g0[j]) * u0[j]; a[4 + j] = silu_f(g1[j]) * u1[j]; }
@@ -65,39 +91,87 @@
                 *(u32x4*)rowp = w; }
     }
 };
-struct EpiResid {
-    static constexpr bool PERM = false, AFTER_DRAIN = false;
-    const float* base; float* out; const float* gate; float coef;
+template <bool NEXT> struct EpiResid {
+    static constexpr bool PERM = true, AFTER_DRAIN = false;
+    const float* base; float* out; const float* gate;
+    const float* ngain; const float* nscale; bf16_t* XG; float* stat;
+    float coef;
     __device__ __forceinline__ void operator()(const f32x4 (&acc)[2][2][4][2], const Unit& u, int wr, int wc, int fr, int fq) const {
-        const int row0 = u.pm * BM + wr * 64 + fr; const int col0 = u.pn * BM + wc * 32 + 4 * fq;
-        const float* grow = gate + (size_t)(u.pm >> 3) * 9216 + col0;
-#pragma unroll
-        for (int bj = 0; bj < 2; ++bj)
-#pragma unroll
-            for (int n = 0; n < 2; ++n) { const f32x4 gv = *(const f32x4*)(grow + bj * HALF + n * 16) * coef;
-#pragma unroll
-                for (int ai = 0; ai < 2; ++ai)
-#pragma unroll
-                    for (int m = 0; m < 4; ++m) { const size_t off = (size_t)(row0 + ai * HALF + m * 16) * 1024 + col0 + bj * HALF + n * 16;
-                        const f32x4 bs = *(const f32x4*)(base + off); *(f32x4*)(out + off) = bs + gv * acc[ai][bj][m][n]; } }
+        const int row0 = u.pm * BM + wr * 64 + fr; const int col0 = u.pn * BM + wc * 32 + 8 * fq; const int b = u.pm >> 3;
+        f32x4 ss[2]; ss[0] = (f32x4){0.f, 0.f, 0.f, 0.f}; ss[1] = ss[0];
+#pragma unroll
+        for (int bj = 0; bj < 2; ++bj) { const int cc = col0 + bj * HALF; const float* gp = gate + (size_t)b * 9216 + cc;
+            const f32x4 gv0 = *(const f32x4*)gp * coef, gv1 = *(const f32x4*)(gp + 4) * coef;
+            f32x4 gn0 = {0.f, 0.f, 0.f, 0.f}, gn1 = gn0;
+            if constexpr (NEXT) { const float* sp = nscale + (size_t)b * 9216 + cc; gn0 = *(const f32x4*)(ngain + cc) * (*(const f32x4*)sp + 1.0f); gn1 = *(const f32x4*)(ngain + cc + 4) * (*(const f32x4*)(sp + 4) + 1.0f); }
+#pragma unroll
+            for (int ai = 0; ai < 2; ++ai) { f32x4 bs0[4], bs1[4];
+#pragma unroll
+                for (int m = 0; m < 4; ++m) { const size_t off = (size_t)(row0 + ai * HALF + m * 16) * 1024 + cc; bs0[m] = *(const f32x4*)(base + off); bs1[m] = *(const f32x4*)(base + off + 4); }
+#pragma unroll
+                for (int m = 0; m < 4; ++m) { const size_t off = (size_t)(row0 + ai * HALF + m * 16) * 1024 + cc;
+                    const f32x4 o0 = bs0[m] + gv0 * acc[ai][bj][m][0], o1 = bs1[m] + gv1 * acc[ai][bj][m][1];
+                    *(f32x4*)(out + off) = o0; *(f32x4*)(out + off + 4) = o1;
+                    if constexpr (NEXT) { ss[ai][m] += ((o0[0] * o0[0] + o0[1] * o0[1]) + (o0[2] * o0[2] + o0[3] * o0[3])) + ((o1[0] * o1[0] + o1[1] * o1[1]) + (o1[2] * o1[2] + o1[3] * o1[3]));
+                        const f32x4 x0 = o0 * gn0, x1 = o1 * gn1; u32x4 w; w.x = cvt_pk_bf16(x0[0], x0[1]); w.y = cvt_pk_bf16(x0[2], x0[3]); w.z = cvt_pk_bf16(x1[0], x1[1]); w.w = cvt_pk_bf16(x1[2], x1[3]);
+                        *(u32x4*)(XG + off) = w; } }
+                asm volatile("" ::: "memory"); } }
+        if constexpr (NEXT) {
+#pragma unroll
+            for (int ai = 0; ai < 2; ++ai)
+#pragma unroll
+                for (int m = 0; m < 4; ++m) { const float t = quad_sum(ss[ai][m]); if (fq == 0) stat[(size_t)(row0 + ai * HALF + m * 16) * 16 + u.pn * 4 + wc] = t; } }
+    }
+};
+struct EpiProj {
+    static constexpr bool PERM = true, AFTER_DRAIN = false;
+    bf16_t* O; const float* stat; const float* bias; float* statq; float* statkv; bf16_t* KR; const float* cs; PG8_LAS float* rsl;
+    __device__ __forceinline__ void operator()(const f32x4 (&acc)[2][2][4][2], const Unit& u, int wr, int wc, int fr, int fq) const {
+        const int row0 = u.pm * BM + wr * 64 + fr; const int col0 = u.pn * BM + wc * 32 + 8 * fq;
+        panel_rstd<16>(stat, u.pm, 1.0f / 1024.0f, rsl);
+        const float* bp = bias + (size_t)(u.pm >> 3) * 1280 + col0;
+        const f32x4 b00 = *(const f32x4*)bp, b01 = *(const f32x4*)(bp + 4), b10 = *(const f32x4*)(bp + HALF), b11 = *(const f32x4*)(bp + HALF + 4);
+#pragma unroll
+        for (int ai = 0; ai < 2; ++ai)
+#pragma unroll
+            for (int m = 0; m < 4; ++m) { const int row = row0 + ai * HALF + m * 16; const float rs = rsl[wr * 64 + fr + ai * HALF + m * 16];
+                const f32x4 v00 = acc[ai][0][m][0] * rs + b00, v01 = acc[ai][0][m][1] * rs + b01, v10 = acc[ai][1][m][0] * rs + b10, v11 = acc[ai][1][m][1] * rs + b11;
+                bf16_t* rowp = O + (size_t)row * 1280 + col0;
+                { u32x4 w; w.x = cvt_pk_bf16(v00[0], v00[1]); w.y = cvt_pk_bf16(v00[2], v00[3]); w.z = cvt_pk_bf16(v01[0], v01[1]); w.w = cvt_pk_bf16(v01[2], v01[3]); *(u32x4*)rowp = w; }
+                if (u.pn < 4) { u32x4 w; w.x = cvt_pk_bf16(v10[0], v10[1]); w.y = cvt_pk_bf16(v10[2], v10[3]); w.z = cvt_pk_bf16(v11[0], v11[1]); w.w = cvt_pk_bf16(v11[2], v11[3]); *(u32x4*)(rowp + HALF) = w; }
+                if (u.pn >= 3) {
+                    float s0 = 0.f, s1 = 0.f;
+#pragma unroll
+                    for (int j = 0; j < 4; ++j) { s0 += v00[j] * v00[j] + v01[j] * v01[j]; s1 += v10[j] * v10[j] + v11[j] * v11[j]; }
+                    if (u.pn == 3) { const float t = quad_sum(s0 + s1); if (fq == 0) statq[(size_t)row * 4 + wc] = t; }
+                    else { const float t = quad_sum(s0); if (fq == 0) statkv[(size_t)row * 4 + wc] = t;
+                        if (wc < 2) { const int g = 4 * wc + fq; const float* c = cs + ((size_t)(row & 2047) * 32 + 4 * g) * 2; const f32x4 c01 = *(const f32x4*)c, c23 = *(const f32x4*)(c + 4);
+                            const float co[4] = {c01[0], c01[2], c23[0], c23[2]}, si[4] = {c01[1], c01[3], c23[1], c23[3]}; float y1[4], y2[4];
+#pragma unroll
+                            for (int j = 0; j < 4; ++j) { const float x1 = v10[j], x2 = v11[j]; y1[j] = x1 * co[j] - x2 * si[j]; y2[j] = x2 * co[j] + x1 * si[j]; }
+                            u32x4 w; w.x = cvt_pk_bf16(y1[0], y1[1]); w.y = cvt_pk_bf16(y1[2], y1[3]); w.z = cvt_pk_bf16(y2[0], y2[1]); w.w = cvt_pk_bf16(y2[2], y2[3]);
+                            *(u32x4*)(KR + (size_t)row * 64 + 8 * g) = w; } } }
+                asm volatile("" ::: "memory"); }
     }
 };
 struct EpiQRope {
     static constexpr bool PERM = true, AFTER_DRAIN = false;
-    bf16_t* O; int ldc; const float* cs; float qscale;
+    bf16_t* O; const float* cs; const float* statq; PG8_LAS float* rsl; int ldc; float qscale;
     __device__ __forceinline__ void operator()(const f32x4 (&acc)[2][2][4][2], const Unit& u, int wr, int wc, int fr, int fq) const {
         const int row0 = u.pm * BM + wr * 64 + fr;
+        panel_rstd<4>(statq, u.pm, 1.0f / 256.0f, rsl);
 #pragma unroll
         for (int bj = 0; bj < 2; ++bj) { const int col0 = u.pn * BM + bj * HALF + wc * 32 + 8 * fq; const int off = col0 % 192; const bool rope = off >= 128; const int g = rope ? ((off - 128) >> 3) : 0;
 #pragma unroll
             for (int ai = 0; ai < 2; ++ai)
 #pragma unroll
                 for (int m = 0; m < 4; ++m) { const int row = row0 + ai * HALF + m * 16; f32x4 v0 = acc[ai][bj][m][0], v1 = acc[ai][bj][m][1];
+                    const float qs = qscale * rsl[wr * 64 + fr + ai * HALF + m * 16];
                     const float* c = cs + ((size_t)(row & 2047) * 32 + 4 * g) * 2; f32x4 c01 = *(const f32x4*)c, c23 = *(const f32x4*)(c + 4);
                     if (!rope) { c01 = (f32x4){1.f, 0.f, 1.f, 0.f}; c23 = c01; }
                     const float co[4] = {c01[0], c01[2], c23[0], c23[2]}, si[4] = {c01[1], c01[3], c23[1], c23[3]};
 #pragma unroll
-                    for (int j = 0; j < 4; ++j) { const float x1 = v0[j], x2 = v1[j]; v0[j] = (x1 * co[j] - x2 * si[j]) * qscale; v1[j] = (x2 * co[j] + x1 * si[j]) * qscale; }
+                    for (int j = 0; j < 4; ++j) { const float x1 = v0[j], x2 = v1[j]; v0[j] = (x1 * co[j] - x2 * si[j]) * qs; v1[j] = (x2 * co[j] + x1 * si[j]) * qs; }
                     u32x4 w; w.x = cvt_pk_bf16(v0[0], v0[1]); w.y = cvt_pk_bf16(v0[2], v0[3]); w.z = cvt_pk_bf16(v1[0], v1[1]); w.w = cvt_pk_bf16(v1[2], v1[3]);
                     *(u32x4*)(O + (size_t)row * ldc + col0) = w;
                     asm volatile("" ::: "memory"); } }
@@ -112,10 +186,11 @@
     unsigned voffA[2], voffB[2];
 #pragma unroll
     for (int i = 0; i < 2; ++i) { int R, C; stage_rc(tid * 16 + i * 8192, R, C); const int Rb = Epi::PERM ? ((R & ~31) + perm32(R & 31)) : R;
-        voffA[i] = (unsigned)(R * K + C) * 2u; voffB[i] = (unsigned)(Rb * K + C) * 2u; }
+        voffA[i] = (unsigned)(R * g.lda + C) * 2u; voffB[i] = (unsigned)(Rb * K + C) * 2u; }
     const size_t kstep = (size_t)(BK * 2);
     const size_t hstep = (size_t)HALF * K * 2;
     const size_t tstep = 2 * hstep;
+    const size_t hstepA = (size_t)HALF * g.lda * 2, tstepA = 2 * hstepA;
     const unsigned ldsw = (unsigned)wid * 1024u;
     const int aoff = lds_byte(wr * 64 + fr, fq * 8), boff = lds_byte(wc * 32 + fr, fq * 8);
 #define PG8_SA(b, h) (((b) * 2 + (h)) * HTB)
@@ -142,16 +217,16 @@
 #pragma unroll
                 for (int n = 0; n < 2; ++n) acc[a][b][m][n] = (f32x4){0.f, 0.f, 0.f, 0.f};
     bf16x8 At[4][2], B0[2][2], B1[2][2];
-    const char* cA = (const char*)g.A + (size_t)cur.pm * tstep; const char* cB = (const char*)g.Bt + (size_t)cur.pn * tstep;
+    const char* cA = (const char*)g.A + (size_t)cur.pm * tstepA; const char* cB = (const char*)g.Bt + (size_t)cur.pn * tstep;
     S.a_ready(cur);
     if constexpr (SP2) {
-        PG8_STAGE(PG8_SB(0, 0), cB, voffB); PG8_STAGE(PG8_SB(0, 1), cB + hstep, voffB); PG8_STAGE(PG8_SA(0, 0), cA, voffA); PG8_STAGE(PG8_SA(0, 1), cA + hstep, voffA);
+        PG8_STAGE(PG8_SB(0, 0), cB, voffB); PG8_STAGE(PG8_SB(0, 1), cB + hstep, voffB); PG8_STAGE(PG8_SA(0, 0), cA, voffA); PG8_STAGE(PG8_SA(0, 1), cA + hstepA, voffA);
         if (wr == 1) PG8_BAR;
         PG8_WAIT_V(2); PG8_BAR;
         PG8_STAGE(PG8_SB(1, 0), cB + kstep, voffB); PG8_STAGE(PG8_SA(1, 0), cA + kstep, voffA); PG8_STAGE(PG8_SB(1, 1), cB + hstep + kstep, voffB);
         PG8_WAIT_V(6); PG8_BAR;
     } else {
-        PG8_STAGE(PG8_SB(0, 0), cB, voffB); PG8_STAGE(PG8_SA(0, 0), cA, voffA); PG8_STAGE(PG8_SB(0, 1), cB + hstep, voffB); PG8_STAGE(PG8_SA(0, 1), cA + hstep, voffA);
+        PG8_STAGE(PG8_SB(0, 0), cB, voffB); PG8_STAGE(PG8_SA(0, 0), cA, voffA); PG8_STAGE(PG8_SB(0, 1), cB + hstep, voffB); PG8_STAGE(PG8_SA(0, 1), cA + hstepA, voffA);
         if (wr == 1) PG8_BAR;
         PG8_WAIT_V(4); PG8_BAR;
         PG8_STAGE(PG8_SB(1, 0), cB + kstep, voffB); PG8_STAGE(PG8_SA(1, 0), cA + kstep, voffA); PG8_STAGE(PG8_SB(1, 1), cB + hstep + kstep, voffB);
@@ -159,7 +234,7 @@
     }
     for (;;) {
         const bool has_next = S.next(ui + 1, nxt);
-        const char* nA = has_next ? (const char*)g.A + (size_t)nxt.pm * tstep : cA; const char* nB = has_next ? (const char*)g.Bt + (size_t)nxt.pn * tstep : cB;
+        const char* nA = has_next ? (const char*)g.A + (size_t)nxt.pm * tstepA : cA; const char* nB = has_next ? (const char*)g.Bt + (size_t)nxt.pn * tstep : cB;
         for (int t = 0; t < nt; t += 2) {
             const bool last = (t == nt - 2);
             const char* a1 = cA + (size_t)(t + 1) * kstep;
@@ -167,16 +242,16 @@
             const char* a3 = a2 + kstep; const char* b3 = b2 + kstep;
             if (last && has_next) S.a_ready(nxt);
             if constexpr (SP2) {
-            PG8_LDB(B0, 0, 0); PG8_LDB(B1, 0, 1); PG8_SCHED; PG8_LDA(At, 0, 0); PG8_STAGE(PG8_SA(1, 1), a1 + hstep, voffA);
+            PG8_LDB(B0, 0, 0); PG8_LDB(B1, 0, 1); PG8_SCHED; PG8_LDA(At, 0, 0); PG8_STAGE(PG8_SA(1, 1), a1 + hstepA, voffA);
             PG8_WAIT_V(8); PG8_WAIT_L(0); PG8_BAR; PG8_MMA(0, 0, At, B0); PG8_MMA(0, 1, At, B1); PG8_BAR; PG8_SCHED;
             PG8_LDA(At, 0, 1); PG8_STAGE(PG8_SB(0, 0), b2, voffB); PG8_STAGE(PG8_SB(0, 1), b2 + hstep, voffB); PG8_STAGE(PG8_SA(0, 0), a2, voffA);
             PG8_WAIT_V(8); PG8_WAIT_L(0); PG8_BAR; PG8_MMA(1, 0, At, B0); PG8_MMA(1, 1, At, B1); PG8_BAR; PG8_SCHED;
-            PG8_LDB(B0, 1, 0); PG8_LDB(B1, 1, 1); PG8_SCHED; PG8_LDA(At, 1, 0); PG8_STAGE(PG8_SA(0, 1), a2 + hstep, voffA);
+            PG8_LDB(B0, 1, 0); PG8_LDB(B1, 1, 1); PG8_SCHED; PG8_LDA(At, 1, 0); PG8_STAGE(PG8_SA(0, 1), a2 + hstepA, voffA);
             PG8_WAIT_V(8); PG8_WAIT_L(0); PG8_BAR; PG8_MMA(0, 0, At, B0); PG8_MMA(0, 1, At, B1); PG8_BAR; PG8_SCHED;
             PG8_LDA(At, 1, 1); PG8_STAGE(PG8_SB(1, 0), b3, voffB); PG8_STAGE(PG8_SB(1, 1), b3 + hstep, voffB); PG8_STAGE(PG8_SA(1, 0), a3, voffA);
             PG8_WAIT_V(8); PG8_WAIT_L(0); PG8_BAR; PG8_MMA(1, 0, At, B0); PG8_MMA(1, 1, At, B1); PG8_BAR; PG8_SCHED;
             } else {
-            PG8_LDB(B0, 0, 0); PG8_SCHED; PG8_LDA(At, 0, 0); PG8_STAGE(PG8_SA(1, 1), a1 + hstep, voffA);
+            PG8_LDB(B0, 0, 0); PG8_SCHED; PG8_LDA(At, 0, 0); PG8_STAGE(PG8_SA(1, 1), a1 + hstepA, voffA);
             PG8_WAIT_L(8); PG8_BAR; PG8_WAIT_L(0); PG8_MMA(0, 0, At, B0); PG8_BAR; PG8_SCHED;
             PG8_LDB(B1, 0, 1); PG8_STAGE(PG8_SB(0, 0), b2, voffB);
             PG8_BAR; PG8_WAIT_L(0); PG8_MMA(0, 1, At, B1); PG8_BAR;
@@ -184,7 +259,7 @@
             PG8_BAR; PG8_WAIT_L(0); PG8_MMA(1, 0, At, B0); PG8_BAR; PG8_SCHED;
             PG8_STAGE(PG8_SB(0, 1), b2 + hstep, voffB);
             PG8_WAIT_V(6); PG8_BAR; PG8_MMA(1, 1, At, B1); PG8_BAR;
-            PG8_LDB(B0, 1, 0); PG8_SCHED; PG8_LDA(At, 1, 0); PG8_STAGE(PG8_SA(0, 1), a2 + hstep, voffA);
+            PG8_LDB(B0, 1, 0); PG8_SCHED; PG8_LDA(At, 1, 0); PG8_STAGE(PG8_SA(0, 1), a2 + hstepA, voffA);
             PG8_WAIT_L(8); PG8_BAR; PG8_WAIT_L(0); PG8_MMA(0, 0, At, B0); PG8_BAR; PG8_SCHED;
             PG8_LDB(B1, 1, 1); PG8_STAGE(PG8_SB(1, 0), b3, voffB);
             PG8_BAR; PG8_WAIT_L(0); PG8_MMA(0, 1, At, B1); PG8_BAR;
@@ -403,7 +478,12 @@
 constexpr size_t WS_QN = 206 * MiB;
 constexpr size_t WS_KVN = 214 * MiB;
 constexpr size_t WS_KR = 218 * MiB;
-constexpr size_t WS_END = 220 * MiB;
+constexpr size_t WS_STATX = 220 * MiB;
+constexpr size_t WS_STATQ = 221 * MiB;
+constexpr size_t WS_STATKV = 221 * MiB + 512 * 1024;
+constexpr size_t WS_BIAS2 = 222 * MiB;
+constexpr size_t WS_BIAS3 = 222 * MiB + 256 * 1024;
+constexpr size_t WS_END = 224 * MiB;
 
 constexpr int LDS_BYTES = 147456;
 
@@ -497,10 +577,10 @@
 };
 
 template <class RowMap>
-__device__ __forceinline__ void transpose_item(const float* W, int K, int N, bf16* WT, LAS float* scr, int item, int lane, RowMap rm) {
+__device__ __forceinline__ void transpose_item(const float* W, int K, int N, bf16* WT, LAS float* scr, int item, int lane, RowMap rm, const float* kgain = nullptr) {
     const int nblk = N / 32, kb = item / nblk, nb = item % nblk, k0 = 64 * kb, n0 = 32 * nb;
 #pragma unroll 8
-    for (int i = 0; i < 32; ++i) { const int kk = 2 * i + (lane >> 5); scr[kk * 33 + (lane & 31)] = W[(size_t)(k0 + kk) * N + n0 + (lane & 31)]; }
+    for (int i = 0; i < 32; ++i) { const int kk = 2 * i + (lane >> 5); float wv = W[(size_t)(k0 + kk) * N + n0 + (lane & 31)]; if (kgain) wv *= kgain[k0 + kk]; scr[kk * 33 + (lane & 31)] = wv; }
     asm volatile("s_waitcnt lgkmcnt(0)" ::: "memory");
     const int c = lane & 7;
 #pragma unroll
@@ -511,6 +591,7 @@
 }
 struct RmId { __device__ __forceinline__ int operator()(int n) const { return n; } };
 struct RmGU { int sel; __device__ __forceinline__ int operator()(int n) const { return (n >> 7) * 256 + sel * 128 + (n & 127); } };
+struct RmIn { __device__ __forceinline__ int operator()(int n) const { if (n < 1152) return n; int i = n - 1152; if (i < 32) return 1152 + 8 * (i >> 2) + (i & 3); i -= 32; return 1152 + 8 * (i >> 2) + 4 + (i & 3); } };
 struct RmUq { __device__ __forceinline__ int operator()(int n) const { const int h = n / 192, off = n % 192; if (off < 128) return n; int i = off - 128; int pos;
         if (i < 32) pos = 8 * (i >> 2) + (i & 3); else { i -= 32; pos = 8 * (i >> 2) + 4 + (i & 3); } return 192 * h + 128 + pos; } };
 
@@ -518,6 +599,47 @@
     if (dist < 16) return dist;
     const float v = __logf((float)dist * (1.0f / 16.0f)) * (16.0f / 2.0794415416798357f);
     int b = 16 + (int)v; return b > 31 ? 31 : b;
+}
+
+__device__ __forceinline__ unsigned char* ld_ptr(LAS unsigned long long* ptab, int i) {
+    const unsigned long long v = ptab[i];
+    const unsigned lo = __builtin_amdgcn_readfirstlane((unsigned)v), hi = __builtin_amdgcn_readfirstlane((unsigned)(v >> 32));
+    return (unsigned char*)(__attribute__((address_space(1))) unsigned char*)(uintptr_t)(((unsigned long long)hi << 32) | lo);
+}
+__device__ __forceinline__ void modnorm(const float* src, const float* gain, const float* MOD, int chunk, bf16* H, int gw, int NGW, int lane) {
+    for (int r8 = gw; r8 < M / 8; r8 += NGW) {
+        const int row0 = r8 * 8, b = row0 / SEQ;
+        const float* shp = MOD + (size_t)b * (N_MOD * D_MODEL) + (size_t)chunk * D_MODEL; const float* scp = shp + D_MODEL;
+        f32x4 gg[4], sh[4];
+#pragma unroll
+        for (int j = 0; j < 4; ++j) { const f32x4 g = ((const f32x4*)gain)[lane + 64 * j], sc = ((const f32x4*)scp)[lane + 64 * j]; gg[j] = g * (1.0f + sc); sh[j] = ((const f32x4*)shp)[lane + 64 * j]; }
+        for (int rr = 0; rr < 8; ++rr) { const int row = row0 + rr;
+            const f32x4* xr = (const f32x4*)(src + (size_t)row * D_MODEL) + lane;
+            f32x4 v[4]; float s = 0.f;
+#pragma unroll
+            for (int j = 0; j < 4; ++j) { v[j] = xr[64 * j]; s += (v[j].x * v[j].x + v[j].y * v[j].y) + (v[j].z * v[j].z + v[j].w * v[j].w); }
+            const float rstd = 1.0f / sqrtf(wave_sum(s) * (1.0f / D_MODEL) + EPS);
+            unsigned long long* o8 = (unsigned long long*)(H + (size_t)row * D_MODEL) + lane;
+#pragma unroll
+            for (int j = 0; j < 4; ++j) { const f32x4 y = v[j] * rstd * gg[j] + sh[j];
+                o8[64 * j] = (unsigned long long)pk2(y.x, y.y) | ((unsigned long long)pk2(y.z, y.w) << 32); } }
+    }
+}
+__device__ __forceinline__ void biasgemv(const bf16* WT, int N, const float* MOD, int chunk, float* BIAS, int gw, int NGW, int lane) {
+    float shv[8][16];
+#pragma unroll
+    for (int b = 0; b < 8; ++b)
+#pragma unroll
+        for (int c = 0; c < 2; ++c) { const float* sp = MOD + (size_t)b * (N_MOD * D_MODEL) + (size_t)chunk * D_MODEL + c * 512 + 8 * lane; const f32x4 a = *(const f32x4*)sp, d = *(const f32x4*)(sp + 4);
+            shv[b][c * 8 + 0] = a[0]; shv[b][c * 8 + 1] = a[1]; shv[b][c * 8 + 2] = a[2]; shv[b][c * 8 + 3] = a[3]; shv[b][c * 8 + 4] = d[0]; shv[b][c * 8 + 5] = d[1]; shv[b][c * 8 + 6] = d[2]; shv[b][c * 8 + 7] = d[3]; }
+    for (int n = gw; n < N; n += NGW) { const bf16* wr_ = WT + (size_t)n * D_MODEL + 8 * lane; const bf16x8 w0 = *(const bf16x8*)wr_, w1 = *(const bf16x8*)(wr_ + 512); float wf[16];
+#pragma unroll
+        for (int j = 0; j < 8; ++j) { wf[j] = bf2f((unsigned short)w0[j]); wf[8 + j] = bf2f((unsigned short)w1[j]); }
+#pragma unroll
+        for (int b = 0; b < 8; ++b) { float sacc = 0.f;
+#pragma unroll
+            for (int j = 0; j < 16; ++j) sacc = fmaf(wf[j], shv[b][j], sacc);
+            sacc = wave_sum(sacc); if (lane == 0) BIAS[(size_t)b * N + n] = sacc; } }
 }
 
 __global__ void __launch_bounds__(NWAVES * 64, 2) fwd_kernel(Args args) {
@@ -527,24 +649,19 @@
     const int G = gridDim.x, bx = blockIdx.x;
     const int vcu = (G % 8 == 0) ? (bx % 8) * (G / 8) + bx / 8 : bx;
     const int gw = vcu * NWAVES + wave, NGW = G * NWAVES;
-    unsigned char* ws = args.ws;
-    const float* x_in = args.in[0]; const float* c_in = args.in[1]; const float* w_mod = args.in[2]; const float* b_mod = args.in[3];
-    const float* norm_ffn1 = args.in[4]; const float* ffn1_gate = args.in[5]; const float* ffn1_up = args.in[6]; const float* ffn1_down = args.in[7];
-    const float* norm_mix = args.in[8]; const float* w_in = args.in[9]; const float* q_norm = args.in[10]; const float* kv_norm = args.in[11];
-    const float* w_uq = args.in[12]; const float* w_ukv = args.in[13]; const float* sinks = args.in[14]; const float* w_o = args.in[15];
-    const float* norm_ffn2 = args.in[16]; const float* ffn2_gate = args.in[17]; const float* ffn2_up = args.in[18]; const float* ffn2_down = args.in[19];
-    const float* rel_bias = args.in[20]; const float* norm_final = args.in[21];
-    float* X = args.out;
-    float* MOD = (float*)(ws + WS_MOD); float* ROPE = (float*)(ws + WS_ROPE);
-    bf16* W1GU = (bf16*)(ws + WS_W1GU); bf16* W1D = (bf16*)(ws + WS_W1D); bf16* W2GU = (bf16*)(ws + WS_W2GU); bf16* W2D = (bf16*)(ws + WS_W2D);
-    bf16* WIN = (bf16*)(ws + WS_WIN); bf16* WO = (bf16*)(ws + WS_WO); bf16* WUQ = (bf16*)(ws + WS_WUQ); bf16* WUKV = (bf16*)(ws + WS_WUKV);
-    bf16* H = (bf16*)(ws + WS_H); bf16* ACT = (bf16*)(ws + WS_ACT); bf16* PROJ = (bf16*)(ws + WS_PROJ); bf16* Qb = (bf16*)(ws + WS_Q);
-    bf16* KV = (bf16*)(ws + WS_KV); bf16* MIX = (bf16*)(ws + WS_MIX); bf16* QN = (bf16*)(ws + WS_QN); bf16* KVN = (bf16*)(ws + WS_KVN); bf16* KR = (bf16*)(ws + WS_KR);
-
     volatile LAS unsigned* MISC = (volatile LAS unsigned*)(lds + 131072 + 320);
+    LAS unsigned long long* ptab = (LAS unsigned long long*)(lds + 131072 + 1024);
     for (int u = tid; u < (LDS_BYTES - 131072) / 4; u += NWAVES * 64) ((LAS unsigned*)(lds + 131072))[u] = 0u;
     __syncthreads();
-    XcdBarrier bar = xcd_barrier_post((unsigned*)(ws + WS_CTL) + 4096, MISC + 8);
+    if (tid < 22) ptab[tid] = (unsigned long long)(uintptr_t)args.in[tid];
+    if (tid == 22) ptab[22] = (unsigned long long)(uintptr_t)args.out;
+    if (tid == 23) ptab[23] = (unsigned long long)(uintptr_t)args.ws;
+    __syncthreads();
+    XcdBarrier bar = xcd_barrier_post((unsigned*)(args.ws + WS_CTL) + 4096, MISC + 8);
+#define LDP(i) ((const float*)ld_ptr(ptab, (i)))
+#define WSP(T, off) ((T*)(ld_ptr(ptab, 23) + (off)))
+#define XOUT ((float*)ld_ptr(ptab, 22))
+#define RSL ((LAS float*)(lds + 131072 + 2048))
     const int lo = args.ph_lo, hi = args.ph_hi;
 #ifndef PH_MASK
 #define PH_MASK 0xFFFFFFFFu
@@ -559,7 +676,7 @@
 #define PHASE(k) for (int rep_ = 0; rep_ < (IN(k) ? 1 + (int)((PROBE_DBL >> (k)) & 1u) : 0); ++rep_)
 #define SEAM(k) do { if (IN(k) && IN((k) + 1)) xcd_barrier(bar); } while (0)
 
-    PHASE(0) {
+    PHASE(0) { const float* c_in = LDP(1); const float* w_mod = LDP(2); const float* b_mod = LDP(3); float* MOD = WSP(float, WS_MOD); float* ROPE = WSP(float, WS_ROPE); bf16* W1GU = WSP(bf16, WS_W1GU); bf16* W1D = WSP(bf16, WS_W1D); bf16* W2GU = WSP(bf16, WS_W2GU); bf16* W2D = WSP(bf16, WS_W2D); bf16* WIN = WSP(bf16, WS_WIN); bf16* WO = WSP(bf16, WS_WO); bf16* WUQ = WSP(bf16, WS_WUQ); bf16* WUKV = WSP(bf16, WS_WUKV);
         for (int u = bx; u < (N_MOD * D_MODEL) / 64; u += G) {
             LAS float* sact = (LAS float*)lds;
             LAS float* part = (LAS float*)(lds + 32768);
@@ -591,86 +708,43 @@
         constexpr int NITEMS = 4 * I_GU + 2 * I_D + I_IN + I_O + I_UQ + I_UKV;
         for (int it = gw; it < NITEMS; it += NGW) {
             int r = it;
-            if (r < I_GU) { transpose_item(ffn1_gate, D_MODEL, D_FF, W1GU, scr, r, lane, RmGU{0}); continue; } r -= I_GU;
-            if (r < I_GU) { transpose_item(ffn1_up, D_MODEL, D_FF, W1GU, scr, r, lane, RmGU{1}); continue; } r -= I_GU;
-            if (r < I_GU) { transpose_item(ffn2_gate, D_MODEL, D_FF, W2GU, scr, r, lane, RmGU{0}); continue; } r -= I_GU;
-            if (r < I_GU) { transpose_item(ffn2_up, D_MODEL, D_FF, W2GU, scr, r, lane, RmGU{1}); continue; } r -= I_GU;
-            if (r < I_D) { transpose_item(ffn1_down, D_FF, D_MODEL, W1D, scr, r, lane, RmId{}); continue; } r -= I_D;
-            if (r < I_D) { transpose_item(ffn2_down, D_FF, D_MODEL, W2D, scr, r, lane, RmId{}); continue; } r -= I_D;
-            if (r < I_IN) { transpose_item(w_in, D_MODEL, D_IN, WIN, scr, r, lane, RmId{}); continue; } r -= I_IN;
-            if (r < I_O) { transpose_item(w_o, D_MODEL, D_MODEL, WO, scr, r, lane, RmId{}); continue; } r -= I_O;
-            if (r < I_UQ) { transpose_item(w_uq, 256, 768, WUQ, scr, r, lane, RmUq{}); continue; } r -= I_UQ;
-            transpose_item(w_ukv, 128, 1024, WUKV, scr, r, lane, RmId{});
+            if (r < I_GU) { transpose_item(LDP(5), D_MODEL, D_FF, W1GU, scr, r, lane, RmGU{0}); continue; } r -= I_GU;
+            if (r < I_GU) { transpose_item(LDP(6), D_MODEL, D_FF, W1GU, scr, r, lane, RmGU{1}); continue; } r -= I_GU;
+            if (r < I_GU) { transpose_item(LDP(17), D_MODEL, D_FF, W2GU, scr, r, lane, RmGU{0}); continue; } r -= I_GU;
+            if (r < I_GU) { transpose_item(LDP(18), D_MODEL, D_FF, W2GU, scr, r, lane, RmGU{1}); continue; } r -= I_GU;
+            if (r < I_D) { transpose_item(LDP(7), D_FF, D_MODEL, W1D, scr, r, lane, RmId{}); continue; } r -= I_D;
+            if (r < I_D) { transpose_item(LDP(19), D_FF, D_MODEL, W2D, scr, r, lane, RmId{}); continue; } r -= I_D;
+            if (r < I_IN) { transpose_item(LDP(9), D_MODEL, D_IN, WIN, scr, r, lane, RmIn{}); continue; } r -= I_IN;
+            if (r < I_O) { transpose_item(LDP(15), D_MODEL, D_MODEL, WO, scr, r, lane, RmId{}); continue; } r -= I_O;
+            if (r < I_UQ) { transpose_item(LDP(12), 256, 768, WUQ, scr, r, lane, RmUq{}, LDP(10)); continue; } r -= I_UQ;
+            transpose_item(LDP(13), 128, 1024, WUKV, scr, r, lane, RmId{}, LDP(11));
         }
         for (int i = bx * (NWAVES * 64) + tid; i < (D_IN_PAD - D_IN) * D_MODEL / 8; i += G * NWAVES * 64) ((v4u*)(WIN + (size_t)D_IN * D_MODEL))[i] = (v4u){0u, 0u, 0u, 0u};
     }
     SEAM(0);
     for (int es_ = 0; es_ < PROBE_SYNCS; ++es_) xcd_barrier(bar);
 
-    auto modnorm = [&](const float* src, const float* gain, int chunk) {
-        for (int r8 = gw; r8 < M / 8; r8 += NGW) {
-            const int row0 = r8 * 8, b = row0 / SEQ;
-            const float* shp = MOD + (size_t)b * (N_MOD * D_MODEL) + (size_t)chunk * D_MODEL; const float* scp = shp + D_MODEL;
-            f32x4 gg[4], sh[4];
-#pragma unroll
-            for (int j = 0; j < 4; ++j) { const f32x4 g = ((const f32x4*)gain)[lane + 64 * j], sc = ((const f32x4*)scp)[lane + 64 * j]; gg[j] = g * (1.0f + sc); sh[j] = ((const f32x4*)shp)[lane + 64 * j]; }
-            for (int rr = 0; rr < 8; ++rr) { const int row = row0 + rr;
-                const f32x4* xr = (const f32x4*)(src + (size_t)row * D_MODEL) + lane;
-                f32x4 v[4]; float s = 0.f;
-#pragma unroll
-                for (int j = 0; j < 4; ++j) { v[j] = xr[64 * j]; s += (v[j].x * v[j].x + v[j].y * v[j].y) + (v[j].z * v[j].z + v[j].w * v[j].w); }
-                const float rstd = 1.0f / sqrtf(wave_sum(s) * (1.0f / D_MODEL) + EPS);
-                unsigned long long* o8 = (unsigned long long*)(H + (size_t)row * D_MODEL) + lane;
-#pragma unroll
-                for (int j = 0; j < 4; ++j) { const f32x4 y = v[j] * rstd * gg[j] + sh[j];
-                    o8[64 * j] = (unsigned long long)pk2(y.x, y.y) | ((unsigned long long)pk2(y.z, y.w) << 32); } }
-        }
-    };
-
-    PHASE(1) modnorm(x_in, norm_ffn1, 0);
+    PHASE(1) { const float* x_in = LDP(0); const float* norm_ffn1 = LDP(4); float* MOD = WSP(float, WS_MOD); bf16* H = WSP(bf16, WS_H); bf16* WIN = WSP(bf16, WS_WIN); bf16* W2GU = WSP(bf16, WS_W2GU); float* BIAS2 = WSP(float, WS_BIAS2); float* BIAS3 = WSP(float, WS_BIAS3);
+        modnorm(x_in, norm_ffn1, MOD, 0, H, gw, NGW, lane); biasgemv(WIN, D_IN_PAD, MOD, 3, BIAS2, gw, NGW, lane); biasgemv(W2GU, 2 * D_FF, MOD, 6, BIAS3, gw, NGW, lane); }
     SEAM(1);
-    PHASE(2) { pg8::Gemm g{H, W1GU, M, 2 * D_FF, D_MODEL}; pg8::StaticOrder S; S.init(M, 2 * D_FF, G, bx); pg8::EpiSwiglu E{ACT, D_FF};
-        pg8::gemm_phase<pg8::EpiSwiglu, pg8::StaticOrder, true, true>(lds, g, S, E); }
+    PHASE(2) { bf16* H = WSP(bf16, WS_H); bf16* W1GU = WSP(bf16, WS_W1GU); bf16* ACT = WSP(bf16, WS_ACT); pg8::Gemm g{H, W1GU, M, 2 * D_FF, D_MODEL, D_MODEL}; pg8::StaticOrder S; S.init(M, 2 * D_FF, G, bx); pg8::EpiSwiglu<false> E{ACT, nullptr, nullptr, RSL, D_FF};
+        pg8::gemm_phase<pg8::EpiSwiglu<false>, pg8::StaticOrder, true, true>(lds, g, S, E); }
     SEAM(2);
-    PHASE(3) { pg8::Gemm g{ACT, W1D, M, D_MODEL, D_FF}; pg8::StaticOrder S; S.init(M, D_MODEL, G, bx); pg8::EpiResid E{x_in, X, MOD + 2 * D_MODEL, 0.5f};
-        pg8::gemm_phase<pg8::EpiResid, pg8::StaticOrder, true, true>(lds, g, S, E); }
+    PHASE(3) { bf16* ACT = WSP(bf16, WS_ACT); bf16* W1D = WSP(bf16, WS_W1D); const float* x_in = LDP(0); float* X = XOUT; float* MOD = WSP(float, WS_MOD); const float* norm_mix = LDP(8); bf16* H = WSP(bf16, WS_H); float* STATX = WSP(float, WS_STATX); pg8::Gemm g{ACT, W1D, M, D_MODEL, D_FF, D_FF}; pg8::StaticOrder S; S.init(M, D_MODEL, G, bx);
+        pg8::EpiResid<true> E{x_in, X, MOD + 2 * D_MODEL, norm_mix, MOD + 4 * D_MODEL, H, STATX, 0.5f};
+        pg8::gemm_phase<pg8::EpiResid<true>, pg8::StaticOrder, true, true>(lds, g, S, E); }
     SEAM(3);
-    PHASE(4) modnorm(X, norm_mix, 3);
+    PHASE(4) { bf16* H = WSP(bf16, WS_H); bf16* WIN = WSP(bf16, WS_WIN); bf16* PROJ = WSP(bf16, WS_PROJ); float* STATX = WSP(float, WS_STATX); float* BIAS2 = WSP(float, WS_BIAS2); float* STATQ = WSP(float, WS_STATQ); float* STATKV = WSP(float, WS_STATKV); bf16* KR = WSP(bf16, WS_KR); float* ROPE = WSP(float, WS_ROPE); pg8::Gemm g{H, WIN, M, D_IN_PAD, D_MODEL, D_MODEL}; pg8::StaticOrder S; S.init(M, D_IN_PAD, G, bx); pg8::EpiProj E{PROJ, STATX, BIAS2, STATQ, STATKV, KR, ROPE, RSL};
+        pg8::gemm_phase<pg8::EpiProj, pg8::StaticOrder, true, true>(lds, g, S, E); }
     SEAM(4);
-    PHASE(5) { pg8::Gemm g{H, WIN, M, D_IN_PAD, D_MODEL}; pg8::StaticOrder S; S.init(M, D_IN_PAD, G, bx); pg8::EpiBf16 E{PROJ, D_IN_PAD};
-        pg8::gemm_phase<pg8::EpiBf16, pg8::StaticOrder, true, true>(lds, g, S, E); }
+    PHASE(5) { bf16* PROJ = WSP(bf16, WS_PROJ); bf16* WUQ = WSP(bf16, WS_WUQ); bf16* Qb = WSP(bf16, WS_Q); float* ROPE = WSP(float, WS_ROPE); float* STATQ = WSP(float, WS_STATQ); bf16* WUKV = WSP(bf16, WS_WUKV); bf16* KV = WSP(bf16, WS_KV); float* STATKV = WSP(float, WS_STATKV);
+        { pg8::Gemm g{PROJ + 768, WUQ, M, 768, 256, D_IN_PAD}; pg8::StaticOrder S; S.init(M, 768, G, bx); pg8::EpiQRope E{Qb, ROPE, STATQ, RSL, 768, 0.07216878364870322f * L2E};
+          pg8::gemm_phase<pg8::EpiQRope, pg8::StaticOrder, true, true>(lds, g, S, E); }
+        { pg8::Gemm g{PROJ + 1024, WUKV, M, 1024, 128, D_IN_PAD}; pg8::StaticOrder S; S.init(M, 1024, G, bx); pg8::EpiBf16<true> E{KV, STATKV, RSL, 1024, 1.0f / 128.0f};
+          pg8::gemm_phase<pg8::EpiBf16<true>, pg8::StaticOrder, true, true>(lds, g, S, E); }
+    }
     SEAM(5);
-    PHASE(6) {
-        const f32x4 qg = ((const f32x4*)q_norm)[lane]; const float kg0 = kv_norm[2 * lane], kg1 = kv_norm[2 * lane + 1];
-        for (int row = gw; row < M; row += NGW) {
-            const bf16* pr = PROJ + (size_t)row * D_IN_PAD;
-            const unsigned long long qraw = ((const unsigned long long*)(pr + 768))[lane]; const unsigned kraw = ((const unsigned*)(pr + 1024))[lane]; const unsigned short rraw = pr[1152 + lane];
-            const float q0 = bf2f((unsigned short)qraw), q1 = bf2f((unsigned short)(qraw >> 16)), q2 = bf2f((unsigned short)(qraw >> 32)), q3 = bf2f((unsigned short)(qraw >> 48));
-            const float k0 = bf2f((unsigned short)kraw), k1 = bf2f((unsigned short)(kraw >> 16)); const float xr = bf2f(rraw);
-            const float qs = wave_sum((q0 * q0 + q1 * q1) + (q2 * q2 + q3 * q3)), ks = wave_sum(k0 * k0 + k1 * k1);
-            const float qr = 1.0f / sqrtf(qs * (1.0f / 256.0f) + EPS), kr = 1.0f / sqrtf(ks * (1.0f / 128.0f) + EPS);
-            ((unsigned long long*)(QN + (size_t)row * 256))[lane] = (unsigned long long)pk2(q0 * qr * qg.x, q1 * qr * qg.y) | ((unsigned long long)pk2(q2 * qr * qg.z, q3 * qr * qg.w) << 32);
-            ((unsigned*)(KVN + (size_t)row * 128))[lane] = pk2(k0 * kr * kg0, k1 * kr * kg1);
-            const float other = __shfl_xor(xr, 32); const int i = lane & 31; const int pos = row & (SEQ - 1);
-            const float co = ROPE[(pos * 32 + i) * 2], si = ROPE[(pos * 32 + i) * 2 + 1];
-            const float y = (lane < 32) ? (xr * co - other * si) : (xr * co + other * si);
-            const int dst = 8 * (i >> 2) + (i & 3) + ((lane < 32) ? 0 : 4);
-            KR[(size_t)row * 64 + dst] = (bf16)f2bf(y);
-        }
-    }
-    SEAM(6);
-    PHASE(7) {
-#ifndef NO_QG
-        { pg8::Gemm g{QN, WUQ, M, 768, 256}; pg8::StaticOrder S; S.init(M, 768, G, bx); pg8::EpiQRope E{Qb, 768, ROPE, 0.07216878364870322f * L2E};
-          pg8::gemm_phase<pg8::EpiQRope, pg8::StaticOrder, true, true>(lds, g, S, E); }
-#endif
-#ifndef NO_KVG
-        { pg8::Gemm g{KVN, WUKV, M, 1024, 128}; pg8::StaticOrder S; S.init(M, 1024, G, bx); pg8::EpiBf16 E{KV, 1024};
-          pg8::gemm_phase<pg8::EpiBf16, pg8::StaticOrder, true, true>(lds, g, S, E); }
-#endif
-    }
-    SEAM(7);
-    PHASE(8) {
+    PHASE(6) { bf16* Qb = WSP(bf16, WS_Q); bf16* KV = WSP(bf16, WS_KV); bf16* KR = WSP(bf16, WS_KR); bf16* MIX = WSP(bf16, WS_MIX); bf16* PROJ = WSP(bf16, WS_PROJ); const float* rel_bias = LDP(20); const float* sinks = LDP(14);
         LAS char* alds = (LAS char*)lds;
         {
             typedef att::Body<128, 64, 128, false> B;
@@ -693,19 +767,19 @@
                         MIX + (rb + r0) * 1024 + 64 * h, 1024, r0, kb0, NT, 128u, 0.125f * L2E, sinks[h] * L2E); }
         }
     }
+    SEAM(6);
+    PHASE(7) { bf16* MIX = WSP(bf16, WS_MIX); bf16* WO = WSP(bf16, WS_WO); float* X = XOUT; float* MOD = WSP(float, WS_MOD); const float* norm_ffn2 = LDP(16); bf16* H = WSP(bf16, WS_H); float* STATX = WSP(float, WS_STATX); pg8::Gemm g{MIX, WO, M, D_MODEL, D_MODEL, D_MODEL}; pg8::StaticOrder S; S.init(M, D_MODEL, G, bx);
+        pg8::EpiResid<true> E{X, X, MOD + 5 * D_MODEL, norm_ffn2, MOD + 7 * D_MODEL, H, STATX, 1.0f};
+        pg8::gemm_phase<pg8::EpiResid<true>, pg8::StaticOrder, true, true>(lds, g, S, E); }
+    SEAM(7);
+    PHASE(8) { bf16* H = WSP(bf16, WS_H); bf16* W2GU = WSP(bf16, WS_W2GU); bf16* ACT = WSP(bf16, WS_ACT); float* STATX = WSP(float, WS_STATX); float* BIAS3 = WSP(float, WS_BIAS3); pg8::Gemm g{H, W2GU, M, 2 * D_FF, D_MODEL, D_MODEL}; pg8::StaticOrder S; S.init(M, 2 * D_FF, G, bx); pg8::EpiSwiglu<true> E{ACT, STATX, BIAS3, RSL, D_FF};
+        pg8::gemm_phase<pg8::EpiSwiglu<true>, pg8::StaticOrder, true, true>(lds, g, S, E); }
     SEAM(8);
-    PHASE(9) { pg8::Gemm g{MIX, WO, M, D_MODEL, D_MODEL}; pg8::StaticOrder S; S.init(M, D_MODEL, G, bx); pg8::EpiResid E{X, X, MOD + 5 * D_MODEL, 1.0f};
-        pg8::gemm_phase<pg8::EpiResid, pg8::StaticOrder, true, true>(lds, g, S, E); }
+    PHASE(9) { bf16* ACT = WSP(bf16, WS_ACT); bf16* W2D = WSP(bf16, WS_W2D); float* X = XOUT; float* MOD = WSP(float, WS_MOD); pg8::Gemm g{ACT, W2D, M, D_MODEL, D_FF, D_FF}; pg8::StaticOrder S; S.init(M, D_MODEL, G, bx);
+        pg8::EpiResid<false> E{X, X, MOD + 8 * D_MODEL, nullptr, nullptr, nullptr, nullptr, 0.5f};
+        pg8::gemm_phase<pg8::EpiResid<false>, pg8::StaticOrder, true, true>(lds, g, S, E); }
     SEAM(9);
-    PHASE(10) modnorm(X, norm_ffn2, 6);
-    SEAM(10);
-    PHASE(11) { pg8::Gemm g{H, W2GU, M, 2 * D_FF, D_MODEL}; pg8::StaticOrder S; S.init(M, 2 * D_FF, G, bx); pg8::EpiSwiglu E{ACT, D_FF};
-        pg8::gemm_phase<pg8::EpiSwiglu, pg8::StaticOrder, true, true>(lds, g, S, E); }
-    SEAM(11);
-    PHASE(12) { pg8::Gemm g{ACT, W2D, M, D_MODEL, D_FF}; pg8::StaticOrder S; S.init(M, D_MODEL, G, bx); pg8::EpiResid E{X, X, MOD + 8 * D_MODEL, 0.5f};
-        pg8::gemm_phase<pg8::EpiResid, pg8::StaticOrder, true, true>(lds, g, S, E); }
-    SEAM(12);
-    PHASE(13) {
+    PHASE(10) { const float* norm_final = LDP(21); float* X = XOUT;
         f32x4 gg[4];
 #pragma unroll
         for (int j = 0; j < 4; ++j) gg[j] = ((const f32x4*)norm_final)[lane + 64 * j];
@@ -719,9 +793,13 @@
 #undef IN
 #undef SEAM
 #undef PHASE
-}
-
-constexpr int N_PHASES = 14;
+#undef LDP
+#undef WSP
+#undef XOUT
+#undef RSL
+}
+
+constexpr int N_PHASES = 11;
 
 extern "C" void kernel_launch(void* const* d_in, const int* in_sizes, int n_in, void* d_out, int out_size, void* d_ws, size_t ws_size, hipStream_t stream) {
     static int grid = 0;
```
